# Kernel optimization log

Measured on AMD Instinct MI355X. Metric: run time of the kernel, lower is better.

## Reference

```python
"""Hybrid diffusion / flow-matching backbone trunk: DEPTH layers of parallel head groups.

Each layer: adaLN-modulated pre-RMSNorm -> ONE combined input projection whose columns are
partitioned among four head groups (A windowed GQA with sinks, B bidirectional Hyena order-2
long convolution, C bidirectional chunkwise mLSTM, D differential attention) -> concatenation
-> ONE output projection -> gated residual; then adaLN-modulated pre-RMSNorm -> expert-choice
routed SwiGLU experts -> gated residual. Context tokens form an un-noised prefix passing through
the same weights (modulated by c_ctx, reading only context); latent tokens read context + latent.

Inputs: x (BATCH, SEQ, D_MODEL), c (BATCH, D_MODEL), ctx (BATCH, CTX_LEN, D_MODEL), c_ctx (D_MODEL,),
plus per-layer weights stacked on a leading DEPTH axis. Output: (BATCH, SEQ, D_MODEL).
"""
import math
import jax
import jax.numpy as jnp
from jax import lax
import numpy as np

D_MODEL = 1024
BATCH = 16
SEQ = 4096
DEPTH = 4

CTX_LEN = 256
GRID_W = 64
D_MIX = D_MODEL
GROUP_W = D_MIX // 4
H_A = 4
HKV_A = 2
G_A = H_A // HKV_A
DH_A = GROUP_W // H_A
WINDOW = 128
BLK = 128
HY_W = GROUP_W
HY_ORDER = 2
HY_SHORT = 3
HY_BANDS = 16
HY_EMB = 1 + 2 * HY_BANDS
HY_HID = 64
HY_TARGET = 1e-2
HY_FAST = 0.3
HY_SLOW = 1.5
H_C = 4
DH_C = GROUP_W // H_C
CHUNK_C = 64
H_D = 4
DH_D = GROUP_W // (2 * H_D)
N_EXPERTS = 16
EC_CAPACITY = 2
D_EXPERT = D_MODEL
ROPE_BASE = 10000.0
EPS = 1e-6
NEG = -1e30
IN_SPLITS = (H_A * DH_A, HKV_A * DH_A, HKV_A * DH_A,
             3 * HY_W,
             H_C * DH_C, H_C * DH_C, H_C * DH_C, H_C * DH_C,
             4 * H_C,
             2 * H_D * DH_D, 2 * H_D * DH_D, 2 * H_D * DH_D)
IN_WIDTH = sum(IN_SPLITS)


def _rms(x, g):
    xf = x.astype(jnp.float32)
    y = xf * lax.rsqrt(jnp.mean(xf * xf, axis=-1, keepdims=True) + EPS)
    return y.astype(x.dtype) * g.astype(x.dtype)


def _split_cols(p):
    return jnp.split(p, np.cumsum(IN_SPLITS)[:-1].tolist(), axis=-1)


def _axial_tables(T, dh):
    rows = T // GRID_W
    r = jnp.broadcast_to(jnp.arange(rows, dtype=jnp.float32)[:, None], (rows, GRID_W)).reshape(T)
    col = jnp.broadcast_to(jnp.arange(GRID_W, dtype=jnp.float32)[None, :], (rows, GRID_W)).reshape(T)
    nf = dh // 4
    inv = ROPE_BASE ** (-jnp.arange(nf, dtype=jnp.float32) / nf)
    ang = jnp.stack([r[:, None] * inv, col[:, None] * inv], axis=1)
    return jnp.cos(ang), jnp.sin(ang)


def _rope2d(x, cos, sin):
    nf = x.shape[-1] // 4
    xr = x.reshape(*x.shape[:-1], 2, 2, nf)
    bshape = (x.shape[1],) + (1,) * (x.ndim - 3) + (2, nf)
    c = cos.reshape(bshape).astype(x.dtype)
    s = sin.reshape(bshape).astype(x.dtype)
    a, b = xr[..., 0, :], xr[..., 1, :]
    return jnp.stack([a * c - b * s, b * c + a * s], axis=-2).reshape(x.shape)


def _sink_softmax(s, sink):
    m = jnp.maximum(jnp.max(s, axis=-1, keepdims=True), sink)
    p = jnp.exp(s - m)
    return p / (jnp.sum(p, axis=-1, keepdims=True) + jnp.exp(sink - m))


def _window_gqa(qc, kc, vc, ql, kl, vl, q_gain, k_gain, sink, cos, sin, ctx_out):
    B, T = ql.shape[:2]
    S = kc.shape[1]
    nb = T // BLK
    scale = DH_A ** -0.5
    sink_hg = sink.astype(jnp.float32).reshape(HKV_A, G_A, 1, 1)
    kc = _rms(kc.reshape(B, S, HKV_A, DH_A), k_gain)
    vc = vc.reshape(B, S, HKV_A, DH_A)
    ql = _rope2d(_rms(ql.reshape(B, T, H_A, DH_A), q_gain), cos, sin)
    kl = _rope2d(_rms(kl.reshape(B, T, HKV_A, DH_A), k_gain), cos, sin)
    qb = ql.reshape(B, nb, BLK, HKV_A, G_A, DH_A)

    def windows(t):
        tp = jnp.pad(t, ((0, 0), (BLK, BLK), (0, 0), (0, 0))).reshape(B, nb + 2, BLK, HKV_A, DH_A)
        return jnp.concatenate([tp[:, :-2], tp[:, 1:-1], tp[:, 2:]], axis=2)

    kw = windows(kl)
    vw = windows(vl.reshape(B, T, HKV_A, DH_A))
    kpos = jnp.arange(-BLK, T + BLK).reshape(nb + 2, BLK)
    kpos = jnp.concatenate([kpos[:-2], kpos[1:-1], kpos[2:]], axis=1)
    qpos = jnp.arange(T).reshape(nb, BLK)
    valid = ((jnp.abs(qpos[:, :, None] - kpos[:, None, :]) <= WINDOW)
             & (kpos >= 0)[:, None, :] & (kpos < T)[:, None, :])
    s_loc = jnp.einsum('bnqhgd,bnkhd->bnhgqk', qb, kw).astype(jnp.float32) * scale
    s_loc = jnp.where(valid[None, :, None, None], s_loc, NEG)
    s_ctx = jnp.einsum('bnqhgd,bkhd->bnhgqk', qb, kc).astype(jnp.float32) * scale
    p = _sink_softmax(jnp.concatenate([s_loc, s_ctx], axis=-1), sink_hg).astype(vl.dtype)
    nk = 3 * BLK
    ol = (jnp.einsum('bnhgqk,bnkhd->bnqhgd', p[..., :nk], vw)
          + jnp.einsum('bnhgqk,bkhd->bnqhgd', p[..., nk:], vc)).reshape(B, T, H_A * DH_A)
    oc = None
    if ctx_out:
        qcg = _rms(qc.reshape(B, S, H_A, DH_A), q_gain).reshape(B, S, HKV_A, G_A, DH_A)
        sc = jnp.einsum('bqhgd,bkhd->bhgqk', qcg, kc).astype(jnp.float32) * scale
        pc = _sink_softmax(sc, sink_hg).astype(vc.dtype)
        oc = jnp.einsum('bhgqk,bkhd->bqhgd', pc, vc).reshape(B, S, H_A * DH_A)
    return oc, ol


def _hyena_spectra(L, fw1, fb1, freq, fw2, fb2, fw3):
    f32 = jnp.float32
    t = jnp.linspace(0.0, 1.0, L, dtype=f32)[:, None]
    w = 2.0 * math.pi * jnp.arange(L, dtype=f32)[:, None] / L
    bands = jnp.linspace(1e-4, HY_BANDS - 1, HY_BANDS, dtype=f32)
    z = jnp.concatenate([t, jnp.cos(bands * w), -jnp.sin(bands * w)], axis=-1)
    fr = freq.astype(f32)
    h = jnp.sin(fr * (z @ fw1.astype(f32) + fb1.astype(f32)))
    h = jnp.sin(fr * (h @ fw2.astype(f32) + fb2.astype(f32)))
    h = (h @ fw3.astype(f32)).reshape(L, 2, HY_ORDER, HY_W)
    deltas = jnp.abs(jnp.linspace(math.log(HY_TARGET) / HY_SLOW, math.log(HY_TARGET) / HY_FAST, HY_W, dtype=f32))
    h = h * jnp.exp(-t * deltas)[:, None, None, :]
    two_sided = jnp.concatenate([h[:, 0], jnp.zeros((1, HY_ORDER, HY_W), f32), jnp.flip(h[1:, 1], axis=0)], axis=0)
    two_sided = two_sided * lax.rsqrt(jnp.sum(two_sided * two_sided, axis=0, keepdims=True) + EPS)
    return jnp.fft.rfft(two_sided, axis=0)


def _fftconv(z, spec, bias):
    L = z.shape[1]
    zf = z.astype(jnp.float32)
    y = jnp.fft.irfft(jnp.fft.rfft(zf, n=2 * L, axis=1) * spec, n=2 * L, axis=1)[:, :L]
    return (y + zf * bias.astype(jnp.float32)).astype(z.dtype)


def _hyena_mixer(uc, ul, conv_w, fw1, fb1, freq, fw2, fb2, fw3, bias, ctx_out):
    def run(u):
        L = u.shape[1]
        up = jnp.pad(u, ((0, 0), (1, 1), (0, 0)))
        u = conv_w[0] * up[:, 0:L] + conv_w[1] * up[:, 1:L + 1] + conv_w[2] * up[:, 2:L + 2]
        v, x1, x2 = jnp.split(u, 3, axis=-1)
        spec = _hyena_spectra(L, fw1, fb1, freq, fw2, fb2, fw3)
        z = v
        for n, gate in enumerate((x1, x2)):
            z = gate * _fftconv(z, spec[:, n], bias[n])
        return z
    return (run(uc) if ctx_out else None), run(ul)


def _mlstm_scan(q, k, v, ig, lf, state, emit):
    B, H, T, d = q.shape
    nc = T // CHUNK_C

    def chunks(t):
        return jnp.moveaxis(t.reshape(B, H, nc, CHUNK_C, *t.shape[3:]), 2, 0)

    tril = jnp.tril(jnp.ones((CHUNK_C, CHUNK_C), dtype=bool))

    def step(carry, xs):
        C, n, m = carry
        qc, kc, vc, ic, fc = xs
        b = jnp.cumsum(fc, axis=-1)
        g_end = b[..., -1:] - b + ic
        m_new = jnp.maximum(b[..., -1] + m, jnp.max(g_end, axis=-1))
        w_prev = jnp.exp(b[..., -1] + m - m_new)
        w_tok = jnp.exp(g_end - m_new[..., None])
        C_new = w_prev[..., None, None] * C + jnp.einsum('bhs,bhse,bhsk->bhek', w_tok, vc, kc)
        n_new = w_prev[..., None] * n + jnp.einsum('bhs,bhsk->bhk', w_tok, kc)
        if not emit:
            return (C_new, n_new, m_new), None
        logw = jnp.where(tril, b[..., :, None] - b[..., None, :] + ic[..., None, :], NEG)
        inter = b + m[..., None]
        m_t = jnp.maximum(inter, jnp.max(logw, axis=-1))
        w_in = jnp.exp(inter - m_t)
        s = jnp.einsum('bhtk,bhsk->bhts', qc, kc) * jnp.exp(logw - m_t[..., None])
        num = w_in[..., None] * jnp.einsum('bhek,bhtk->bhte', C, qc) + jnp.einsum('bhts,bhse->bhte', s, vc)
        den = w_in * jnp.einsum('bhk,bhtk->bht', n, qc) + jnp.sum(s, axis=-1)
        h = num / jnp.maximum(jnp.abs(den), jnp.exp(-m_t))[..., None]
        return (C_new, n_new, m_new), h

    carry, hs = lax.scan(step, state, tuple(chunks(t) for t in (q, k, v, ig, lf)))
    if not emit:
        return None, carry
    return jnp.moveaxis(hs, 0, 2).reshape(B, H, T, d), carry


def _mlstm_mixer(pc, pl, b_gate, norm_gain, ctx_out):
    f32 = jnp.float32

    def prep(q, k, v, g):
        B, L = q.shape[:2]

        def heads(t):
            return jnp.swapaxes(t.reshape(B, L, H_C, DH_C), 1, 2).astype(f32)

        gates = jnp.moveaxis(g.reshape(B, L, 4, H_C).astype(f32) + b_gate.astype(f32), 1, -1)
        return heads(q), heads(k) * DH_C ** -0.5, heads(v), gates

    qc, kc, vc, oc_pre, gc = pc
    ql, kl, vl, ol_pre, gl = pl
    Qc, Kc, Vc, Gc = prep(qc, kc, vc, gc)
    Ql, Kl, Vl, Gl = prep(ql, kl, vl, gl)
    B = ql.shape[0]
    s0 = (jnp.zeros((B, H_C, DH_C, DH_C), f32), jnp.zeros((B, H_C, DH_C), f32), jnp.zeros((B, H_C), f32))
    lsig = jax.nn.log_sigmoid

    def flip(t):
        return jnp.flip(t, axis=2)

    hcf, sf = _mlstm_scan(Qc, Kc, Vc, Gc[:, 0], lsig(Gc[:, 2]), s0, ctx_out)
    hlf, _ = _mlstm_scan(Ql, Kl, Vl, Gl[:, 0], lsig(Gl[:, 2]), sf, True)
    hcb, sb = _mlstm_scan(flip(Qc), flip(Kc), flip(Vc), flip(Gc[:, 1]), flip(lsig(Gc[:, 3])), s0, ctx_out)
    hlb, _ = _mlstm_scan(flip(Ql), flip(Kl), flip(Vl), flip(Gl[:, 1]), flip(lsig(Gl[:, 3])), sb, True)

    def out(h, o_pre):
        B_, L = o_pre.shape[:2]
        h = jnp.swapaxes(h, 1, 2)
        o = jax.nn.sigmoid(o_pre.reshape(B_, L, H_C, DH_C).astype(f32))
        return (o * _rms(h, norm_gain)).astype(o_pre.dtype).reshape(B_, L, H_C * DH_C)

    yl = out(hlf + flip(hlb), ol_pre)
    yc = out(hcf + flip(hcb), oc_pre) if ctx_out else None
    return yc, yl


def _diff_attn(qc, kc, vc, ql, kl, vl, q_gain, k_gain, lq1, lk1, lq2, lk2, sub_gain, lam_init, cos, sin, ctx_out):
    B, T = ql.shape[:2]
    S = kc.shape[1]
    nb = T // BLK
    scale = DH_D ** -0.5
    f32 = jnp.float32
    lam = (jnp.exp(jnp.sum(lq1.astype(f32) * lk1.astype(f32)))
           - jnp.exp(jnp.sum(lq2.astype(f32) * lk2.astype(f32))) + lam_init)
    kc = _rms(kc.reshape(B, S, H_D, 2, DH_D), k_gain)
    vc = vc.reshape(B, S, H_D, 2 * DH_D)
    ql = _rope2d(_rms(ql.reshape(B, T, H_D, 2, DH_D), q_gain), cos, sin)
    kl = _rope2d(_rms(kl.reshape(B, T, H_D, 2, DH_D), k_gain), cos, sin)
    k_all = jnp.concatenate([kl, kc], axis=1)
    v_all = jnp.concatenate([vl.reshape(B, T, H_D, 2 * DH_D), vc], axis=1)

    def attend(q, k, v):
        s = jnp.einsum('bqhcd,bkhcd->bhcqk', q, k).astype(f32) * scale
        p = jax.nn.softmax(s, axis=-1)
        a = (p[:, :, 0] - lam * p[:, :, 1]).astype(v.dtype)
        return jnp.einsum('bhqk,bkhe->bqhe', a, v)

    def post(o):
        return (_rms(o, sub_gain) * (1.0 - lam_init)).reshape(*o.shape[:2], H_D * 2 * DH_D)

    qb = jnp.moveaxis(ql.reshape(B, nb, BLK, H_D, 2, DH_D), 1, 0)
    ol = lax.map(lambda q: attend(q, k_all, v_all), qb)
    ol = post(jnp.moveaxis(ol, 0, 1).reshape(B, T, H_D, 2 * DH_D))
    oc = post(attend(_rms(qc.reshape(B, S, H_D, 2, DH_D), q_gain), kc, vc)) if ctx_out else None
    return oc, ol


def _expert_choice_ffn(h, w_router, w_g, w_u, w_d):
    B, T, D = h.shape
    cap = (EC_CAPACITY * T) // N_EXPERTS
    aff = jax.nn.softmax((h @ w_router).astype(jnp.float32), axis=-1)
    gate, idx = lax.top_k(jnp.swapaxes(aff, 1, 2), cap)
    bidx = jnp.arange(B)[:, None, None]
    xe = h[bidx, idx]
    a = jnp.einsum('becd,edf->becf', xe, w_g)
    u = jnp.einsum('becd,edf->becf', xe, w_u)
    y = jnp.einsum('becf,efd->becd', jax.nn.silu(a) * u, w_d) * gate[..., None].astype(h.dtype)
    return jnp.zeros_like(h).at[bidx, idx].add(y)


def setup_inputs(seed: int = 0) -> dict:
    key = jax.random.key(seed)
    ks = iter(list(jax.random.split(key, 48)))
    f32 = jnp.float32

    def nrm(shape, s):
        return jax.random.normal(next(ks), shape, f32) * s

    def gain(shape):
        return 1.0 + nrm(shape, 0.05)

    L, D = DEPTH, D_MODEL
    b_gate = jnp.concatenate([nrm((L, 2, H_C), 0.1),
                              jnp.linspace(3.0, 6.0, H_C, dtype=f32) + nrm((L, 2, H_C), 0.1)], axis=1)
    return {
        'x': nrm((BATCH, SEQ, D), 1.0),
        'c': nrm((BATCH, D), 1.0),
        'ctx': nrm((BATCH, CTX_LEN, D), 1.0),
        'c_ctx': nrm((D,), 1.0),
        'w_ada': nrm((L, D, 6 * D), 0.5 * D ** -0.5),
        'b_ada': nrm((L, 6 * D), 0.02),
        'norm1_g': gain((L, D)),
        'norm2_g': gain((L, D)),
        'w_in': nrm((L, D, IN_WIDTH), D ** -0.5),
        'b_gate': b_gate,
        'a_qnorm': gain((L, DH_A)),
        'a_knorm': gain((L, DH_A)),
        'a_sink': nrm((L, H_A), 0.5),
        'hy_conv': nrm((L, HY_SHORT, 3 * HY_W), HY_SHORT ** -0.5),
        'hy_fw1': nrm((L, HY_EMB, HY_HID), HY_EMB ** -0.5),
        'hy_fb1': nrm((L, HY_HID), 0.02),
        'hy_freq': gain((L, HY_HID)),
        'hy_fw2': nrm((L, HY_HID, HY_HID), HY_HID ** -0.5),
        'hy_fb2': nrm((L, HY_HID), 0.02),
        'hy_fw3': nrm((L, HY_HID, 2 * HY_ORDER * HY_W), HY_HID ** -0.5),
        'hy_bias': nrm((L, HY_ORDER, HY_W), 0.5),
        'ml_norm': gain((L, DH_C)),
        'd_qnorm': gain((L, DH_D)),
        'd_knorm': gain((L, DH_D)),
        'd_lq1': nrm((L, DH_D), 0.1),
        'd_lk1': nrm((L, DH_D), 0.1),
        'd_lq2': nrm((L, DH_D), 0.1),
        'd_lk2': nrm((L, DH_D), 0.1),
        'd_subnorm': gain((L, 2 * DH_D)),
        'w_out': nrm((L, D_MIX, D), D_MIX ** -0.5),
        'w_router': nrm((L, D, N_EXPERTS), D ** -0.5),
        'w_e_gate': nrm((L, N_EXPERTS, D, D_EXPERT), D ** -0.5),
        'w_e_up': nrm((L, N_EXPERTS, D, D_EXPERT), D ** -0.5),
        'w_e_down': nrm((L, N_EXPERTS, D_EXPERT, D), D_EXPERT ** -0.5),
    }


def reference(x, c, ctx, c_ctx, w_ada, b_ada, norm1_g, norm2_g, w_in, b_gate,
              a_qnorm, a_knorm, a_sink,
              hy_conv, hy_fw1, hy_fb1, hy_freq, hy_fw2, hy_fb2, hy_fw3, hy_bias,
              ml_norm, d_qnorm, d_knorm, d_lq1, d_lk1, d_lq2, d_lk2, d_subnorm,
              w_out, w_router, w_e_gate, w_e_up, w_e_down):
    T = x.shape[1]
    cos_a, sin_a = _axial_tables(T, DH_A)
    cos_d, sin_d = _axial_tables(T, DH_D)
    silu_c = jax.nn.silu(c)
    silu_cc = jax.nn.silu(c_ctx)
    for l in range(DEPTH):
        last = l == DEPTH - 1
        ctx_out = not last
        lam_init = 0.8 - 0.6 * math.exp(-0.3 * l)
        mod_l = (silu_c @ w_ada[l] + b_ada[l])[:, None, :]
        mod_c = (silu_cc @ w_ada[l] + b_ada[l])[None, None, :]
        sh1l, sc1l, gt1l, sh2l, sc2l, gt2l = jnp.split(mod_l, 6, axis=-1)
        sh1c, sc1c, gt1c, sh2c, sc2c, gt2c = jnp.split(mod_c, 6, axis=-1)

        hl = _rms(x, norm1_g[l]) * (1.0 + sc1l) + sh1l
        hc = _rms(ctx, norm1_g[l]) * (1.0 + sc1c) + sh1c
        pl = _split_cols(hl @ w_in[l])
        pc = _split_cols(hc @ w_in[l])
        ya_c, ya_l = _window_gqa(pc[0], pc[1], pc[2], pl[0], pl[1], pl[2],
                                 a_qnorm[l], a_knorm[l], a_sink[l], cos_a, sin_a, ctx_out)
        yb_c, yb_l = _hyena_mixer(pc[3], pl[3], hy_conv[l], hy_fw1[l], hy_fb1[l], hy_freq[l],
                                  hy_fw2[l], hy_fb2[l], hy_fw3[l], hy_bias[l], ctx_out)
        yc_c, yc_l = _mlstm_mixer(pc[4:9], pl[4:9], b_gate[l], ml_norm[l], ctx_out)
        yd_c, yd_l = _diff_attn(pc[9], pc[10], pc[11], pl[9], pl[10], pl[11],
                                d_qnorm[l], d_knorm[l], d_lq1[l], d_lk1[l], d_lq2[l], d_lk2[l],
                                d_subnorm[l], lam_init, cos_d, sin_d, ctx_out)
        x = x + gt1l * (jnp.concatenate([ya_l, yb_l, yc_l, yd_l], axis=-1) @ w_out[l])

        x = x + gt2l * _expert_choice_ffn(_rms(x, norm2_g[l]) * (1.0 + sc2l) + sh2l,
                                          w_router[l], w_e_gate[l], w_e_up[l], w_e_down[l])
        if ctx_out:
            ctx = ctx + gt1c * (jnp.concatenate([ya_c, yb_c, yc_c, yd_c], axis=-1) @ w_out[l])
            ctx = ctx + gt2c * _expert_choice_ffn(_rms(ctx, norm2_g[l]) * (1.0 + sc2c) + sh2c,
                                                  w_router[l], w_e_gate[l], w_e_up[l], w_e_down[l])
    return x
```

## Files before the change

### kernel.hip

```cpp
#define DUPMASK 0
#include <hip/hip_runtime.h>
#include <stdint.h>
#include <stdio.h>

typedef unsigned short bf16_t;
typedef short bf16x8 __attribute__((ext_vector_type(8)));
typedef short s16x4 __attribute__((ext_vector_type(4)));
typedef float f32x4 __attribute__((ext_vector_type(4)));
typedef float f32x16 __attribute__((ext_vector_type(16)));
typedef unsigned u32x4 __attribute__((ext_vector_type(4)));
typedef unsigned u32x2 __attribute__((ext_vector_type(2)));
#define LAS __attribute__((address_space(3)))

#define NB 16
#define TL 4096
#define TCX 256
#define DM 1024
#define NROWL 65536
#define NROWC 4096
#define NROW 69632
#define PW 2304
#define INW 3088
#define NEXP 16
#define CAPL 512
#define CAPC 32
#define SLOTS_E 8704
#define NSLOT 139264
#define DEPTH 4
#define NTHR 512
#define LDS_BYTES 155648
#define EPSF 1e-6f
#define LOG2E 1.4426950408889634f

constexpr size_t al256(size_t x) { return (x + 255) & ~size_t(255); }
constexpr size_t WS_BAR   = 0;
constexpr size_t WS_MOD   = al256(WS_BAR + 16384);
constexpr size_t WS_HID2L = al256(WS_MOD + (size_t)17 * 6144 * 4);
constexpr size_t WS_HID2C = al256(WS_HID2L + (size_t)4096 * 64 * 4);
constexpr size_t WS_GATES = al256(WS_HID2C + (size_t)256 * 64 * 4);
constexpr size_t WS_AFF   = al256(WS_GATES + (size_t)NROW * 16 * 4);
constexpr size_t WS_SROW  = al256(WS_AFF + (size_t)NROW * 16 * 4);
constexpr size_t WS_SGATE = al256(WS_SROW + (size_t)NSLOT * 4);
constexpr size_t WS_INV   = al256(WS_SGATE + (size_t)NSLOT * 4);
constexpr size_t WS_MLS   = al256(WS_INV + (size_t)NROW * 16 * 4);
constexpr size_t WS_FBUF  = al256(WS_MLS + (size_t)128 * 68 * 4 * 4);
constexpr size_t WS_CTX   = al256(WS_FBUF + (size_t)256 * 8256 * 2);
constexpr size_t WS_U     = al256(WS_CTX + (size_t)NROWC * DM * 4);
constexpr size_t WS_WOUT  = al256(WS_U + (size_t)(NROW + 3072) * DM * 2);
constexpr size_t WS_WGU   = al256(WS_WOUT + (size_t)DM * DM * 2);
constexpr size_t WS_WD    = al256(WS_WGU + (size_t)NEXP * 2048 * DM * 2);
constexpr size_t WS_P     = al256(WS_WD + (size_t)NEXP * DM * DM * 2);
constexpr size_t WS_UT    = al256(WS_P + (size_t)NROW * PW * 2);
constexpr size_t WS_XE    = al256(WS_UT + (size_t)768 * NROW * 2);
constexpr size_t WS_END   = al256(WS_XE + (size_t)NSLOT * DM * 2);
constexpr size_t WS_HID   = WS_P;
constexpr size_t WS_MLA   = WS_XE;
constexpr size_t WS_YT    = al256(WS_MLA + (size_t)128 * 68 * 4160 * 4);
static_assert(WS_YT + (size_t)256 * NROW * 2 <= WS_END, "alias overflow");
static_assert((size_t)NSLOT * DM * 2 <= (size_t)NROW * PW * 2, "hid alias overflow");

struct Params {
    const float* in[34];
    float* out;
    unsigned char* ws;
};
enum { I_X = 0, I_C, I_CTX, I_CCTX, I_WADA, I_BADA, I_N1G, I_N2G, I_WIN, I_BGATE, I_AQN, I_AKN, I_ASINK, I_HYCONV, I_FW1, I_FB1, I_FREQ, I_FW2, I_FB2, I_FW3,
       I_HYBIAS, I_MLNORM, I_DQN, I_DKN, I_LQ1, I_LK1, I_LQ2, I_LK2, I_DSUB, I_WOUT, I_WROUTER, I_WEG, I_WEU, I_WED };

__device__ __forceinline__ int my_tid() { int t = threadIdx.x; asm volatile("" : "+v"(t)); return t; }
#define GAS __attribute__((address_space(1)))
__device__ __forceinline__ unsigned char* launder_ws(unsigned char* q) { GAS unsigned char* g = (GAS unsigned char*)q; asm volatile("" : "+s"(g)); return (unsigned char*)g; }
__device__ __forceinline__ float bf2f(bf16_t v) { return __uint_as_float((unsigned)v << 16); }
__device__ __forceinline__ bf16_t f2bf(float f) { unsigned u = __float_as_uint(f); u += 0x7fffu + ((u >> 16) & 1u); return (bf16_t)(u >> 16); }
__device__ __forceinline__ unsigned pack_bf16(float lo, float hi) { return (unsigned)f2bf(lo) | ((unsigned)f2bf(hi) << 16); }
__device__ __forceinline__ float bflo(unsigned w) { return __uint_as_float(w << 16); }
__device__ __forceinline__ float bfhi(unsigned w) { return __uint_as_float(w & 0xffff0000u); }
__device__ __forceinline__ float wave_sum(float v) {
#pragma unroll
    for (int o = 32; o >= 1; o >>= 1) v += __shfl_xor(v, o);
    return v;
}
__device__ __forceinline__ float wave_max(float v) {
#pragma unroll
    for (int o = 32; o >= 1; o >>= 1) v = fmaxf(v, __shfl_xor(v, o));
    return v;
}
__device__ __forceinline__ float fast_exp2(float x) { return __builtin_amdgcn_exp2f(x); }
__device__ __forceinline__ float log_sigmoid(float x) { return fminf(x, 0.f) - log1pf(expf(-fabsf(x))); }

#define XB_TMO      128
#define XB_XCNT(j)  (256  + 64 * (j))
#define XB_XSUB(j)  (1280 + 64 * (j))
#define XB_XGEN(j)  (2304 + 64 * (j))
#define XB_TOP      3328
#define XB_TOPGEN   3392
#define XCD_BAR_WORDS 3456
#define XB_SPIN_CAP (1u << 22)

__device__ __forceinline__ unsigned xb_ld(unsigned* p)              { return __hip_atomic_load(p, __ATOMIC_RELAXED, __HIP_MEMORY_SCOPE_AGENT); }
__device__ __forceinline__ unsigned xb_add(unsigned* p, unsigned v) { return __hip_atomic_fetch_add(p, v, __ATOMIC_RELAXED, __HIP_MEMORY_SCOPE_AGENT); }
__device__ __forceinline__ unsigned xb_xcc_id() { return (unsigned)__builtin_amdgcn_s_getreg((3 << 11) | 20) & 0xFu; }
#define XB_SPIN(cond, bar) do { unsigned _sp = 0; while (cond) { __builtin_amdgcn_s_sleep(1); \
    if ((++_sp & 255u) == 0u) { if (xb_ld(&(bar)[XB_TMO])) break; if (_sp > XB_SPIN_CAP) { atomicAdd(&(bar)[XB_TMO], 1u); break; } } } } while (0)

struct XcdBarrier { unsigned* bar; unsigned x; volatile LAS unsigned* st; };

__device__ __forceinline__ XcdBarrier xcd_barrier_post(unsigned* bar, volatile LAS unsigned* st) {
    XcdBarrier b; b.bar = bar; b.x = xb_xcc_id(); b.st = st;
    if (threadIdx.x == 0) (void)xb_add(&bar[XB_XCNT(b.x)], 1u);
    return b;
}
__device__ __forceinline__ void xcd_barrier_complete(unsigned* bar, unsigned x, unsigned& nloc, unsigned& nx) {
    const unsigned G = gridDim.x * gridDim.y * gridDim.z;
    unsigned sum, cnt, mine, sp = 0u;
    for (;;) {
        sum = 0u; cnt = 0u; mine = 0u;
#pragma unroll
        for (unsigned j = 0; j < 16; ++j) { const unsigned c = xb_ld(&bar[XB_XCNT(j)]); sum += c; cnt += (c > 0u) ? 1u : 0u; mine = (j == x) ? c : mine; }
        if (sum == G) break;
        __builtin_amdgcn_s_sleep(1);
        if ((++sp & 255u) == 0u) { if (xb_ld(&bar[XB_TMO])) break; if (sp > XB_SPIN_CAP) { atomicAdd(&bar[XB_TMO], 1u); break; } }
    }
    nloc = mine > 0u ? mine : 1u; nx = cnt > 0u ? cnt : 1u;
}
__device__ __forceinline__ void xcd_barrier(const XcdBarrier& b) {
    asm volatile("s_waitcnt vmcnt(0)" ::: "memory");
    __syncthreads();
    if (threadIdx.x == 0) {
        unsigned* bar = b.bar;
        __builtin_amdgcn_s_waitcnt(0);
        unsigned nloc = b.st[0], nx = b.st[1];
        if (nloc == 0u) { xcd_barrier_complete(bar, b.x, nloc, nx); b.st[0] = nloc; b.st[1] = nx; }
        const unsigned old = xb_add(&bar[XB_XSUB(b.x)], 1u);
        const unsigned gen = old / nloc;
        if (old + 1u == (gen + 1u) * nloc) {
            __builtin_amdgcn_fence(__ATOMIC_RELEASE, "agent");
            asm volatile("s_waitcnt vmcnt(0)" ::: "memory");
            const unsigned og = xb_add(&bar[XB_TOP], 1u);
            const unsigned tg = og / nx;
            if (og + 1u == (tg + 1u) * nx) xb_add(&bar[XB_TOPGEN], 1u);
            else XB_SPIN(xb_ld(&bar[XB_TOPGEN]) == tg, bar);
            __builtin_amdgcn_fence(__ATOMIC_ACQUIRE, "agent");
            xb_add(&bar[XB_XGEN(b.x)], 1u);
            asm volatile("s_waitcnt vmcnt(0)" ::: "memory");
        } else {
            XB_SPIN(xb_ld(&bar[XB_XGEN(b.x)]) == gen, bar);
            __builtin_amdgcn_fence(__ATOMIC_ACQUIRE, "agent");
            asm volatile("s_waitcnt vmcnt(0)" ::: "memory");
        }
    }
    __syncthreads();
}

namespace pg8 {
constexpr int BM = 256, BK = 64, HALF = 128, HTB = HALF * BK * 2, STAGE_BYTES = 8 * HTB, NXCD = 8, WGM = 8;
__host__ __device__ __forceinline__ int lds_byte(int r, int c) { const int st = (r >> 4) * 2 + (c >> 5), rr = r & 15, cc = c & 31, ob = rr * 64 + cc * 2; return st * 1024 + (ob ^ (((ob >> 9) & 1) << 5)); }
__host__ __device__ __forceinline__ void stage_rc(int b, int& R, int& C) { const int st = b / 1024, sb = b % 1024, swz = sb ^ (((sb >> 9) & 1) << 5); R = (st >> 1) * 16 + swz / 64; C = (st & 1) * 32 + (swz % 64) / 2; }
__host__ __device__ __forceinline__ int perm32(int rho) { const int n = rho >> 4, i = rho & 15; return 8 * (i >> 2) + 4 * n + (i & 3); }
struct Unit { int pm, pn; };
struct Gemm { const bf16_t* A; const bf16_t* Bt; int M, N, K; };
__device__ __forceinline__ unsigned cvt_pk_bf16(float lo, float hi) { unsigned r; asm volatile("v_cvt_pk_bf16_f32 %0, %1, %2" : "=v"(r) : "v"(lo), "v"(hi)); return r; }

__device__ __forceinline__ void static_unit(int L, int nM, int nN, int& pm, int& pn) {
    const int nwg = nM * nN; int wgid = L;
    { const int q = nwg / NXCD, r = nwg % NXCD, xcd = wgid % NXCD, off = wgid / NXCD; wgid = (xcd < r ? xcd * (q + 1) : r * (q + 1) + (xcd - r) * q) + off; }
    const int nig = WGM * nN, gid = wgid / nig, fm = gid * WGM, gsz = (nM - fm) < WGM ? (nM - fm) : WGM;
    pm = fm + ((wgid % nig) % gsz); pn = (wgid % nig) / gsz;
}

template <class Epi, class Sched>
__device__ __forceinline__ void gemm_phase(LAS unsigned char* lds, const Gemm g, const Sched& S, const Epi& E) {
    const int tid = my_tid(), wid = __builtin_amdgcn_readfirstlane(tid >> 6), lane = tid & 63, wr = wid >> 2, wc = wid & 3, fr = lane & 15, fq = lane >> 4;
    const int K = g.K, nt = K / BK;
    unsigned voffA[2], voffB[2];
#pragma unroll
    for (int i = 0; i < 2; ++i) { int R, C; stage_rc(tid * 16 + i * 8192, R, C); const int Rb = Epi::PERM ? ((R & ~31) + perm32(R & 31)) : R;
        voffA[i] = (unsigned)(R * K + C) * 2u; voffB[i] = (unsigned)(Rb * K + C) * 2u; }
    const size_t kstep = (size_t)(BK * 2);
    const size_t hstep = (size_t)HALF * K * 2;
    const size_t tstep = 2 * hstep;
    const unsigned ldsw = (unsigned)wid * 1024u;
    const int aoff = lds_byte(wr * 64 + fr, fq * 8), boff = lds_byte(wc * 32 + fr, fq * 8);
#define PG8_SA(b, h) (((b) * 2 + (h)) * HTB)
#define PG8_SB(b, h) ((4 + (b) * 2 + (h)) * HTB)
#define PG8_STAGE(bufoff, gbase, voff) do { _Pragma("unroll") for (int _i = 0; _i < 2; ++_i) \
        __builtin_amdgcn_global_load_lds((const unsigned*)((const char*)(gbase) + (voff)[_i]), (LAS unsigned*)(lds + (bufoff) + ldsw + _i * 8192), 16, 0, 0); } while (0)
#define PG8_LDA(dst, b, h) do { _Pragma("unroll") for (int m = 0; m < 4; ++m) _Pragma("unroll") for (int k = 0; k < 2; ++k) dst[m][k] = *(const LAS bf16x8*)(lds + PG8_SA(b, h) + aoff + m * 2048 + k * 1024); } while (0)
#define PG8_LDB(dst, b, h) do { _Pragma("unroll") for (int n = 0; n < 2; ++n) _Pragma("unroll") for (int k = 0; k < 2; ++k) dst[n][k] = *(const LAS bf16x8*)(lds + PG8_SB(b, h) + boff + n * 2048 + k * 1024); } while (0)
#define PG8_MMA(ai, bj, At, Bt) do { __builtin_amdgcn_s_setprio(1); _Pragma("unroll") for (int m = 0; m < 4; ++m) _Pragma("unroll") for (int n = 0; n < 2; ++n) _Pragma("unroll") for (int k = 0; k < 2; ++k) \
        acc[ai][bj][m][n] = __builtin_amdgcn_mfma_f32_16x16x32_bf16(Bt[n][k], At[m][k], acc[ai][bj][m][n], 0, 0, 0); __builtin_amdgcn_s_setprio(0); } while (0)
#define PG8_WAIT_V(n) asm volatile("s_waitcnt vmcnt(" #n ")" ::: "memory")
#define PG8_WAIT_L(n) asm volatile("s_waitcnt lgkmcnt(" #n ")" ::: "memory")
#define PG8_BAR __builtin_amdgcn_s_barrier()
#define PG8_SCHED __builtin_amdgcn_sched_barrier(0)
    Unit cur, nxt; int ui = 0;
    if (!S.next(0, cur)) return;
    f32x4 acc[2][2][4][2];
#pragma unroll
    for (int a = 0; a < 2; ++a)
#pragma unroll
        for (int b = 0; b < 2; ++b)
#pragma unroll
            for (int m = 0; m < 4; ++m)
#pragma unroll
                for (int n = 0; n < 2; ++n) acc[a][b][m][n] = (f32x4){0.f, 0.f, 0.f, 0.f};
    bf16x8 At[4][2], B0[2][2], B1[2][2];
    const char* cA = (const char*)g.A + (size_t)cur.pm * tstep; const char* cB = (const char*)g.Bt + (size_t)cur.pn * tstep;
    PG8_STAGE(PG8_SB(0, 0), cB, voffB); PG8_STAGE(PG8_SA(0, 0), cA, voffA); PG8_STAGE(PG8_SB(0, 1), cB + hstep, voffB); PG8_STAGE(PG8_SA(0, 1), cA + hstep, voffA);
    if (wr == 1) PG8_BAR;
    PG8_WAIT_V(4); PG8_BAR;
    PG8_STAGE(PG8_SB(1, 0), cB + kstep, voffB); PG8_STAGE(PG8_SA(1, 0), cA + kstep, voffA); PG8_STAGE(PG8_SB(1, 1), cB + hstep + kstep, voffB);
    PG8_WAIT_V(6); PG8_BAR;
    for (;;) {
        const bool has_next = S.next(ui + 1, nxt);
        const char* nA = has_next ? (const char*)g.A + (size_t)nxt.pm * tstep : cA; const char* nB = has_next ? (const char*)g.Bt + (size_t)nxt.pn * tstep : cB;
        for (int t = 0; t < nt; t += 2) {
            const bool last = (t == nt - 2);
            const char* a1 = cA + (size_t)(t + 1) * kstep;
            const char* a2 = last ? nA : cA + (size_t)(t + 2) * kstep; const char* b2 = last ? nB : cB + (size_t)(t + 2) * kstep;
            const char* a3 = a2 + kstep; const char* b3 = b2 + kstep;
            PG8_LDB(B0, 0, 0); PG8_SCHED; PG8_LDA(At, 0, 0); PG8_STAGE(PG8_SA(1, 1), a1 + hstep, voffA);
            PG8_WAIT_L(8); PG8_BAR; PG8_WAIT_L(0); PG8_MMA(0, 0, At, B0); PG8_BAR; PG8_SCHED;
            PG8_LDB(B1, 0, 1); PG8_STAGE(PG8_SB(0, 0), b2, voffB);
            PG8_BAR; PG8_WAIT_L(0); PG8_MMA(0, 1, At, B1); PG8_BAR;
            PG8_LDA(At, 0, 1); PG8_STAGE(PG8_SA(0, 0), a2, voffA);
            PG8_BAR; PG8_WAIT_L(0); PG8_MMA(1, 0, At, B0); PG8_BAR; PG8_SCHED;
            PG8_STAGE(PG8_SB(0, 1), b2 + hstep, voffB);
            PG8_WAIT_V(6); PG8_BAR; PG8_MMA(1, 1, At, B1); PG8_BAR;
            PG8_LDB(B0, 1, 0); PG8_SCHED; PG8_LDA(At, 1, 0); PG8_STAGE(PG8_SA(0, 1), a2 + hstep, voffA);
            PG8_WAIT_L(8); PG8_BAR; PG8_WAIT_L(0); PG8_MMA(0, 0, At, B0); PG8_BAR; PG8_SCHED;
            PG8_LDB(B1, 1, 1); PG8_STAGE(PG8_SB(1, 0), b3, voffB);
            PG8_BAR; PG8_WAIT_L(0); PG8_MMA(0, 1, At, B1); PG8_BAR;
            PG8_LDA(At, 1, 1); PG8_STAGE(PG8_SA(1, 0), a3, voffA);
            PG8_BAR; PG8_WAIT_L(0); PG8_MMA(1, 0, At, B0); PG8_BAR; PG8_SCHED;
            PG8_STAGE(PG8_SB(1, 1), b3 + hstep, voffB);
            PG8_WAIT_V(6); PG8_BAR; PG8_MMA(1, 1, At, B1); PG8_BAR;
        }
        E(acc, cur, wr, wc, fr, fq);
        if (!has_next) break;
#pragma unroll
        for (int a = 0; a < 2; ++a)
#pragma unroll
            for (int b = 0; b < 2; ++b)
#pragma unroll
                for (int m = 0; m < 4; ++m)
#pragma unroll
                    for (int n = 0; n < 2; ++n) acc[a][b][m][n] = (f32x4){0.f, 0.f, 0.f, 0.f};
        cur = nxt; cA = nA; cB = nB; ++ui;
    }
    PG8_WAIT_V(0);
    if (wr == 0) PG8_BAR;
    PG8_BAR;
#undef PG8_SA
#undef PG8_SB
#undef PG8_STAGE
#undef PG8_LDA
#undef PG8_LDB
#undef PG8_MMA
#undef PG8_WAIT_V
#undef PG8_WAIT_L
#undef PG8_BAR
#undef PG8_SCHED
}
}
using pg8::Unit;
struct InProjOrder { int G, c;
    __device__ __forceinline__ bool next(int i, Unit& u) const {
        const int L = i * G + c; if (L >= 3264) return false;
        int pm, pn;
        if (L < 2448) { pg8::static_unit(L, 272, 9, pm, pn); u.pm = pm; u.pn = 272 + pn; }
        else { pg8::static_unit(L - 2448, 3, 272, pm, pn); u.pm = 281 + pm; u.pn = pn; }
        return true; } };
struct OutProjOrder { int G, c;
    __device__ __forceinline__ bool next(int i, Unit& u) const {
        const int L = i * G + c; if (L >= 1088) return false;
        pg8::static_unit(L, 272, 4, u.pm, u.pn); return true; } };
struct GateUpOrder { int G, c;
    __device__ __forceinline__ bool next(int i, Unit& u) const {
        const int L = i * G + c; if (L >= 4352) return false;
        const int e = L / 272; int pm, pn; pg8::static_unit(L - e * 272, 34, 8, pm, pn); u.pm = e * 34 + pm; u.pn = e * 8 + pn; return true; } };
struct DownOrder { int G, c;
    __device__ __forceinline__ bool next(int i, Unit& u) const {
        const int L = i * G + c; if (L >= 2176) return false;
        const int e = L / 136; int pm, pn; pg8::static_unit(L - e * 136, 34, 4, pm, pn); u.pm = e * 34 + pm; u.pn = e * 4 + pn; return true; } };

struct EpiInProj { static constexpr bool PERM = true; bf16_t* P; bf16_t* UT;
    __device__ __forceinline__ void operator()(const f32x4 (&acc)[2][2][4][2], const Unit& u, int wr, int wc, int fr, int fq) const {
        bf16_t* base; int ldc, rt, ct;
        if (u.pn >= 272) { base = P; ldc = PW; rt = u.pm; ct = u.pn - 272; } else { base = UT; ldc = NROW; rt = u.pm - 281; ct = u.pn; }
        const int row0 = rt * 256 + wr * 64 + fr, col0 = ct * 256 + wc * 32 + 8 * fq;
#pragma unroll
        for (int ai = 0; ai < 2; ++ai)
#pragma unroll
            for (int m = 0; m < 4; ++m) { bf16_t* rowp = base + (size_t)(row0 + ai * 128 + m * 16) * ldc + col0;
#pragma unroll
                for (int bj = 0; bj < 2; ++bj) { const f32x4 v0 = acc[ai][bj][m][0], v1 = acc[ai][bj][m][1];
                    u32x4 w; w.x = pg8::cvt_pk_bf16(v0[0], v0[1]); w.y = pg8::cvt_pk_bf16(v0[2], v0[3]); w.z = pg8::cvt_pk_bf16(v1[0], v1[1]); w.w = pg8::cvt_pk_bf16(v1[2], v1[3]);
                    *(u32x4*)(rowp + bj * 128) = w; } }
    } };
__device__ __forceinline__ float silu_mul(float g, float u) { return g * u * __builtin_amdgcn_rcpf(1.0f + fast_exp2(-g * LOG2E)); }
struct EpiGU { static constexpr bool PERM = true; bf16_t* HID;
    __device__ __forceinline__ void operator()(const f32x4 (&acc)[2][2][4][2], const Unit& u, int wr, int wc, int fr, int fq) const {
        const int row0 = u.pm * 256 + wr * 64 + fr, col0 = (u.pn & 7) * 128 + wc * 32 + 8 * fq;
#pragma unroll
        for (int ai = 0; ai < 2; ++ai)
#pragma unroll
            for (int m = 0; m < 4; ++m) { bf16_t* rowp = HID + (size_t)(row0 + ai * 128 + m * 16) * DM + col0;
                const f32x4 g0 = acc[ai][0][m][0], g1 = acc[ai][0][m][1], u0 = acc[ai][1][m][0], u1 = acc[ai][1][m][1];
                u32x4 w; w.x = pg8::cvt_pk_bf16(silu_mul(g0[0], u0[0]), silu_mul(g0[1], u0[1])); w.y = pg8::cvt_pk_bf16(silu_mul(g0[2], u0[2]), silu_mul(g0[3], u0[3]));
                w.z = pg8::cvt_pk_bf16(silu_mul(g1[0], u1[0]), silu_mul(g1[1], u1[1])); w.w = pg8::cvt_pk_bf16(silu_mul(g1[2], u1[2]), silu_mul(g1[3], u1[3]));
                *(u32x4*)rowp = w; }
    } };
struct EpiDown { static constexpr bool PERM = true; bf16_t* Y; const float* sgate;
    __device__ __forceinline__ void operator()(const f32x4 (&acc)[2][2][4][2], const Unit& u, int wr, int wc, int fr, int fq) const {
        const int row0 = u.pm * 256 + wr * 64 + fr, col0 = (u.pn & 3) * 256 + wc * 32 + 8 * fq;
#pragma unroll
        for (int ai = 0; ai < 2; ++ai)
#pragma unroll
            for (int m = 0; m < 4; ++m) { const int r = row0 + ai * 128 + m * 16; const float gt = sgate[r]; bf16_t* rowp = Y + (size_t)r * DM + col0;
#pragma unroll
                for (int bj = 0; bj < 2; ++bj) { const f32x4 v0 = acc[ai][bj][m][0] * gt, v1 = acc[ai][bj][m][1] * gt;
                    u32x4 w; w.x = pg8::cvt_pk_bf16(v0[0], v0[1]); w.y = pg8::cvt_pk_bf16(v0[2], v0[3]); w.z = pg8::cvt_pk_bf16(v1[0], v1[1]); w.w = pg8::cvt_pk_bf16(v1[2], v1[3]);
                    *(u32x4*)(rowp + bj * 128) = w; } }
    } };
struct EpiOut { static constexpr bool PERM = false; const float* srcL; const float* srcC; float* dstL; float* dstC; const float* MOD;
    __device__ __forceinline__ void operator()(const f32x4 (&acc)[2][2][4][2], const Unit& u, int wr, int wc, int fr, int fq) const {
        const float* src; float* dst; const float* gt; int rbase;
        if (u.pm < 256) { src = srcL; dst = dstL; rbase = u.pm * 256; gt = MOD + (size_t)(u.pm >> 4) * 6144 + 2048; }
        else { src = srcC; dst = dstC; rbase = (u.pm - 256) * 256; gt = MOD + (size_t)16 * 6144 + 2048; }
        const int row0 = rbase + wr * 64 + fr, col0 = u.pn * 256 + wc * 32 + 4 * fq;
        f32x4 gv[2][2];
#pragma unroll
        for (int bj = 0; bj < 2; ++bj)
#pragma unroll
            for (int n = 0; n < 2; ++n) gv[bj][n] = *(const f32x4*)(gt + col0 + bj * 128 + n * 16);
#pragma unroll
        for (int ai = 0; ai < 2; ++ai)
#pragma unroll
            for (int m = 0; m < 4; ++m) { const size_t off = (size_t)(row0 + ai * 128 + m * 16) * DM + col0;
#pragma unroll
                for (int bj = 0; bj < 2; ++bj)
#pragma unroll
                    for (int n = 0; n < 2; ++n) { const f32x4 s = *(const f32x4*)(src + off + bj * 128 + n * 16);
                        *(f32x4*)(dst + off + bj * 128 + n * 16) = s + gv[bj][n] * acc[ai][bj][m][n]; } }
    } };

__device__ __forceinline__ f32x16 mma32(const bf16_t* A, int lda, const bf16_t* Bt, int ldb, int K, f32x16 acc, int lane) {
    const int r = lane & 31, h = lane >> 5;
    const bf16_t* ap = A + r * lda + 8 * h; const bf16_t* bp = Bt + r * ldb + 8 * h;
    for (int k = 0; k < K; k += 16) {
        const bf16x8 a = *(const bf16x8*)(ap + k); const bf16x8 b = *(const bf16x8*)(bp + k);
        acc = __builtin_amdgcn_mfma_f32_32x32x16_bf16(a, b, acc, 0, 0, 0);
    }
    return acc;
}
#define CROW(reg, lane) (((reg) & 3) + 8 * ((reg) >> 2) + 4 * ((lane) >> 5))
typedef short v4i16_t __attribute__((ext_vector_type(4)));
__device__ __forceinline__ s16x4 tr_read(const LAS unsigned char* ptr) { return __builtin_bit_cast(s16x4, __builtin_amdgcn_ds_read_tr16_b64_v4i16((LAS v4i16_t*)ptr)); }
__device__ __forceinline__ void transpose_tile(unsigned char* smem, const float* __restrict__ src, int src_ld, int src_col0, int k0, bf16_t* __restrict__ dst, int n0) {
    float* tile = (float*)smem;
    const int t = my_tid();
#pragma unroll
    for (int p = 0; p < 2; ++p) {
        const int j = (t >> 4) + 32 * p;
        const float4 v = *(const float4*)(src + (size_t)(k0 + j) * src_ld + src_col0 + (t & 15) * 4);
        float* d = tile + j * 65 + (t & 15) * 4; d[0] = v.x; d[1] = v.y; d[2] = v.z; d[3] = v.w;
    }
    __syncthreads();
    { const int i = t >> 3, kc = (t & 7) * 8;
      u32x4 w;
      w.x = pack_bf16(tile[(kc + 0) * 65 + i], tile[(kc + 1) * 65 + i]); w.y = pack_bf16(tile[(kc + 2) * 65 + i], tile[(kc + 3) * 65 + i]);
      w.z = pack_bf16(tile[(kc + 4) * 65 + i], tile[(kc + 5) * 65 + i]); w.w = pack_bf16(tile[(kc + 6) * 65 + i], tile[(kc + 7) * 65 + i]);
      *(u32x4*)(dst + (size_t)(n0 + i) * DM + k0 + kc) = w; }
    __syncthreads();
}

__device__ __forceinline__ void phase_W(const Params& p, int l, unsigned char* smem) {
    unsigned char* ws = launder_ws(p.ws);
    const int tid = my_tid(), G = gridDim.x, bid = blockIdx.x;
    { int4* inv4 = (int4*)(ws + WS_INV); const int n4 = NROW * 16 / 4;
      for (int i = bid * NTHR + tid; i < n4; i += G * NTHR) inv4[i] = make_int4(-1, -1, -1, -1); }
    const float* w_in = p.in[I_WIN] + (size_t)l * DM * INW;
    const float* w_out = p.in[I_WOUT] + (size_t)l * DM * DM;
    const float* weg = p.in[I_WEG] + (size_t)l * NEXP * DM * DM;
    const float* weu = p.in[I_WEU] + (size_t)l * NEXP * DM * DM;
    const float* wed = p.in[I_WED] + (size_t)l * NEXP * DM * DM;
    bf16_t* WinT = (bf16_t*)(ws + WS_U) + (size_t)NROW * DM;
    bf16_t* WoutT = (bf16_t*)(ws + WS_WOUT);
    bf16_t* WguT = (bf16_t*)(ws + WS_WGU);
    bf16_t* WdT = (bf16_t*)(ws + WS_WD);
    const int N_IN = 768, N_OUT = 256, N_GU = 8192, N_D = 4096, N_ADA = 96, N_HID = 544;
    const int total = N_IN + N_OUT + N_GU + N_D + N_ADA + N_HID;
    for (int it = bid; it < total; it += G) {
        int x = it;
        if (x < N_IN) { const int nt = x >> 4, kt = x & 15, n0 = nt * 64;
            int sc; if (n0 < 512) sc = n0; else if (n0 < 1536) sc = n0 + 768; else if (n0 < 2304) sc = n0 + 784; else sc = n0 - 1792;
            transpose_tile(smem, w_in, INW, sc, kt * 64, WinT, n0); continue; }
        x -= N_IN;
        if (x < N_OUT) { const int nt = x >> 4, kt = x & 15; transpose_tile(smem, w_out, DM, nt * 64, kt * 64, WoutT, nt * 64); continue; }
        x -= N_OUT;
        if (x < N_GU) { const int e = x >> 9, r = x & 511, nt = r >> 4, kt = r & 15, n0 = nt * 64;
            const int j = n0 >> 8, rr = n0 & 255;
            const float* src = (rr < 128 ? weg : weu) + (size_t)e * DM * DM;
            const int sc = j * 128 + (rr & 127);
            transpose_tile(smem, src, DM, sc, kt * 64, WguT + (size_t)e * 2048 * DM, n0); continue; }
        x -= N_GU;
        if (x < N_D) { const int e = x >> 8, r = x & 255, nt = r >> 4, kt = r & 15;
            transpose_tile(smem, wed + (size_t)e * DM * DM, DM, nt * 64, kt * 64, WdT + (size_t)e * DM * DM, nt * 64); continue; }
        x -= N_D;
        if (x < N_ADA) {
            const int n0 = x * 64;
            float* sv = (float*)smem;
            float* red = sv + 17 * 1024;
            const float* c = p.in[I_C]; const float* cc = p.in[I_CCTX];
            for (int idx = tid; idx < 17 * 1024; idx += NTHR) { const int r = idx >> 10, k = idx & 1023; const float v = r < 16 ? c[r * 1024 + k] : cc[k]; sv[idx] = v / (1.0f + expf(-v)); }
            __syncthreads();
            const int w = tid >> 6, lane = tid & 63;
            float acc[17];
#pragma unroll
            for (int r = 0; r < 17; ++r) acc[r] = 0.f;
            const float* wa = p.in[I_WADA] + (size_t)l * DM * 6144 + n0 + lane;
#pragma unroll 2
            for (int k = 128 * w; k < 128 * w + 128; ++k) { const float wv = wa[(size_t)k * 6144];
#pragma unroll
                for (int r = 0; r < 17; ++r) acc[r] += sv[r * 1024 + k] * wv; }
#pragma unroll
            for (int r = 0; r < 17; ++r) red[(w * 17 + r) * 64 + lane] = acc[r];
            __syncthreads();
            float* MOD = (float*)(ws + WS_MOD); const float* ba = p.in[I_BADA] + (size_t)l * 6144;
            for (int idx = tid; idx < 17 * 64; idx += NTHR) { const int r = idx >> 6, j = idx & 63; float s = ba[n0 + j];
#pragma unroll
                for (int ww = 0; ww < 8; ++ww) s += red[(ww * 17 + r) * 64 + j];
                MOD[(size_t)r * 6144 + n0 + j] = s; }
            __syncthreads();
            continue; }
        x -= N_ADA;
        {
            const bool isc = x >= 512; const int L = isc ? 256 : 4096; const int lagbase = (isc ? x - 512 : x) * 8;
            float* zf = (float*)smem;
            float* h1s = zf + 8 * 36;
            const int li = tid >> 6, j = tid & 63, lag = lagbase + li;
            if (j < 33) { float v;
                if (j == 0) v = (float)lag / (float)(L - 1);
                else { const int bi = (j - 1) & 15; const float band = 1e-4f + (float)bi * ((15.0f - 1e-4f) / 15.0f); const float w = 6.283185307179586f * (float)lag / (float)L; const float a = band * w;
                       v = (j <= 16) ? cosf(a) : -sinf(a); }
                zf[li * 36 + j] = v; }
            __syncthreads();
            const float* fw1 = p.in[I_FW1] + (size_t)l * 33 * 64; const float* fb1 = p.in[I_FB1] + l * 64; const float* fr = p.in[I_FREQ] + l * 64;
            const float* fw2 = p.in[I_FW2] + (size_t)l * 64 * 64; const float* fb2 = p.in[I_FB2] + l * 64;
            float a = fb1[j];
#pragma unroll 3
            for (int i = 0; i < 33; ++i) a += zf[li * 36 + i] * fw1[i * 64 + j];
            h1s[li * 64 + j] = sinf(fr[j] * a);
            __syncthreads();
            float a2 = fb2[j];
#pragma unroll 4
            for (int i = 0; i < 64; ++i) a2 += h1s[li * 64 + i] * fw2[i * 64 + j];
            float* H2 = (float*)(ws + (isc ? WS_HID2C : WS_HID2L));
            H2[(size_t)lag * 64 + j] = sinf(fr[j] * a2);
            __syncthreads();
        }
    }
}

template <int WHICH>
__device__ __forceinline__ void phase_norm(const Params& p, int l, unsigned char* smem) {
    unsigned char* ws = launder_ws(p.ws);
    const int tid = my_tid(), lane = tid & 63, wave = tid >> 6;
    float* Wg = (float*)smem;
    for (int idx = tid; idx < 16384; idx += NTHR) { const int k = idx >> 4, j = idx & 15;
        Wg[j * 1024 + k] = (WHICH == 1) ? p.in[I_WIN][(size_t)l * DM * INW + (size_t)k * INW + 2304 + j] : p.in[I_WROUTER][(size_t)l * DM * 16 + k * 16 + j]; }
    __syncthreads();
    const float* gain = p.in[WHICH == 1 ? I_N1G : I_N2G] + (size_t)l * DM;
    const float* MOD = (const float*)(ws + WS_MOD);
    bf16_t* U = (bf16_t*)(ws + WS_U);
    float* outv = (float*)(ws + (WHICH == 1 ? WS_GATES : WS_AFF));
    const float* xl = (WHICH == 1 && l == 0) ? p.in[I_X] : p.out;
    const float* xc = (WHICH == 1 && l == 0) ? p.in[I_CTX] : (const float*)(ws + WS_CTX);
    for (int row = blockIdx.x * 8 + wave; row < NROW; row += gridDim.x * 8) {
        const float* src = row < NROWL ? xl + (size_t)row * DM : xc + (size_t)(row - NROWL) * DM;
        const float* mod = MOD + (size_t)(row < NROWL ? (row >> 12) : 16) * 6144 + (WHICH == 1 ? 0 : 3072);
        float ss = 0.f;
#pragma unroll
        for (int i = 0; i < 4; ++i) { const float4 v = *(const float4*)(src + 256 * i + 4 * lane); ss += v.x * v.x + v.y * v.y + v.z * v.z + v.w * v.w; }
        ss = wave_sum(ss);
        const float inv = rsqrtf(ss * (1.0f / 1024.0f) + EPSF);
        float part[16];
#pragma unroll
        for (int j = 0; j < 16; ++j) part[j] = 0.f;
#pragma unroll 1
        for (int i = 0; i < 4; ++i) { const int k = 256 * i + 4 * lane;
            const float4 v = *(const float4*)(src + k);
            const float4 g = *(const float4*)(gain + k), sh = *(const float4*)(mod + k), sc = *(const float4*)(mod + 1024 + k);
            float4 h; h.x = v.x * inv * g.x * (1.f + sc.x) + sh.x; h.y = v.y * inv * g.y * (1.f + sc.y) + sh.y; h.z = v.z * inv * g.z * (1.f + sc.z) + sh.z; h.w = v.w * inv * g.w * (1.f + sc.w) + sh.w;
            u32x2 w; w.x = pack_bf16(h.x, h.y); w.y = pack_bf16(h.z, h.w);
            *(u32x2*)(U + (size_t)row * DM + k) = w;
#pragma unroll
            for (int j = 0; j < 16; ++j) { const float4 wv = *(const float4*)(Wg + j * 1024 + k); part[j] += h.x * wv.x + h.y * wv.y + h.z * wv.z + h.w * wv.w; } }
        float v8[8], v4[4], v2[2], v1;
        { const bool up = (lane & 32) != 0;
#pragma unroll
          for (int j = 0; j < 8; ++j) { const float send = up ? part[j] : part[8 + j], keep = up ? part[8 + j] : part[j]; v8[j] = keep + __shfl_xor(send, 32); } }
        { const bool up = (lane & 16) != 0;
#pragma unroll
          for (int j = 0; j < 4; ++j) { const float send = up ? v8[j] : v8[4 + j], keep = up ? v8[4 + j] : v8[j]; v4[j] = keep + __shfl_xor(send, 16); } }
        { const bool up = (lane & 8) != 0;
#pragma unroll
          for (int j = 0; j < 2; ++j) { const float send = up ? v4[j] : v4[2 + j], keep = up ? v4[2 + j] : v4[j]; v2[j] = keep + __shfl_xor(send, 8); } }
        { const bool up = (lane & 4) != 0; const float send = up ? v2[0] : v2[1], keep = up ? v2[1] : v2[0]; v1 = keep + __shfl_xor(send, 4); }
        v1 += __shfl_xor(v1, 2); v1 += __shfl_xor(v1, 1);
        const int jx = ((lane >> 5) & 1) * 8 + ((lane >> 4) & 1) * 4 + ((lane >> 3) & 1) * 2 + ((lane >> 2) & 1);
        float val = v1;
        if (WHICH == 2) { const float mx = wave_max(v1); const float e = expf(v1 - mx); const float sum = wave_sum(e) * 0.25f; val = e / sum; }
        if ((lane & 3) == 0) outv[(size_t)row * 16 + jx] = val;
    }
    __syncthreads();
}

__device__ __forceinline__ void phase_prep(const Params& p, int l, unsigned char* smem) {
    unsigned char* ws = launder_ws(p.ws);
    const int tid = my_tid(), lane = tid & 63, wave = tid >> 6;
    float2* ropeA = (float2*)smem;
    float2* ropeD = ropeA + 64 * 16;
    for (int idx = tid; idx < 64 * 16; idx += NTHR) { const int pos = idx >> 4, f = idx & 15; const float inv = powf(10000.0f, -(float)f / 16.0f); float s, c; sincosf((float)pos * inv, &s, &c); ropeA[idx] = make_float2(c, s); }
    for (int idx = tid; idx < 64 * 8; idx += NTHR) { const int pos = idx >> 3, f = idx & 7; const float inv = powf(10000.0f, -(float)f / 8.0f); float s, c; sincosf((float)pos * inv, &s, &c); ropeD[idx] = make_float2(c, s); }
    __syncthreads();
    bf16_t* P = (bf16_t*)(ws + WS_P);
    const float* aqn = p.in[I_AQN] + l * 64; const float* akn = p.in[I_AKN] + l * 64;
    const float* dqn = p.in[I_DQN] + l * 32; const float* dkn = p.in[I_DKN] + l * 32;
    for (int row = blockIdx.x * 8 + wave; row < NROW; row += gridDim.x * 8) {
        const bool lat = row < NROWL; const int t = row & 4095; const int prow = t >> 6, pcol = t & 63;
        bf16_t* pr = P + (size_t)row * PW;
        {
            const int vec = min(lane >> 3, 5), ch = lane & 7; const bool act = lane < 48;
            bf16_t* ptr = pr + vec * 64 + ch * 8;
            const u32x4 raw = *(const u32x4*)ptr;
            float x[8]; x[0] = bflo(raw.x); x[1] = bfhi(raw.x); x[2] = bflo(raw.y); x[3] = bfhi(raw.y); x[4] = bflo(raw.z); x[5] = bfhi(raw.z); x[6] = bflo(raw.w); x[7] = bfhi(raw.w);
            float ss = 0.f;
#pragma unroll
            for (int i = 0; i < 8; ++i) ss += x[i] * x[i];
            ss += __shfl_xor(ss, 1); ss += __shfl_xor(ss, 2); ss += __shfl_xor(ss, 4);
            const float inv = rsqrtf(ss * (1.0f / 64.0f) + EPSF);
            const float* gn = (vec < 4 ? aqn : akn) + ch * 8;
            const float qs = vec < 4 ? 0.125f * LOG2E : 1.0f;
            const int axis = ch >> 2, half = (ch >> 1) & 1; const int pos = axis == 0 ? prow : pcol;
            float o[8];
#pragma unroll
            for (int i = 0; i < 8; ++i) { const float y = x[i] * inv * gn[i]; const float pr2 = __shfl_xor(y, 2);
                if (lat) { const float2 cs = ropeA[pos * 16 + 8 * (ch & 1) + i]; o[i] = (half == 0 ? y * cs.x - pr2 * cs.y : y * cs.x + pr2 * cs.y) * qs; } else o[i] = y * qs; }
            if (act) { u32x4 w; w.x = pack_bf16(o[0], o[1]); w.y = pack_bf16(o[2], o[3]); w.z = pack_bf16(o[4], o[5]); w.w = pack_bf16(o[6], o[7]); *(u32x4*)ptr = w; }
        }
        {
            const int vec = lane >> 2, ch = lane & 3;
            bf16_t* ptr = pr + 1536 + vec * 32 + ch * 8;
            const u32x4 raw = *(const u32x4*)ptr;
            float x[8]; x[0] = bflo(raw.x); x[1] = bfhi(raw.x); x[2] = bflo(raw.y); x[3] = bfhi(raw.y); x[4] = bflo(raw.z); x[5] = bfhi(raw.z); x[6] = bflo(raw.w); x[7] = bfhi(raw.w);
            float ss = 0.f;
#pragma unroll
            for (int i = 0; i < 8; ++i) ss += x[i] * x[i];
            ss += __shfl_xor(ss, 1); ss += __shfl_xor(ss, 2);
            const float inv = rsqrtf(ss * (1.0f / 32.0f) + EPSF);
            const float* gn = (vec < 8 ? dqn : dkn) + ch * 8;
            const float qs = vec < 8 ? 0.17677669529663687f * LOG2E : 1.0f;
            const int axis = ch >> 1, half = ch & 1; const int pos = axis == 0 ? prow : pcol;
            float o[8];
#pragma unroll
            for (int i = 0; i < 8; ++i) { const float y = x[i] * inv * gn[i]; const float pr2 = __shfl_xor(y, 1);
                if (lat) { const float2 cs = ropeD[pos * 8 + i]; o[i] = (half == 0 ? y * cs.x - pr2 * cs.y : y * cs.x + pr2 * cs.y) * qs; } else o[i] = y * qs; }
            u32x4 w; w.x = pack_bf16(o[0], o[1]); w.y = pack_bf16(o[2], o[3]); w.z = pack_bf16(o[4], o[5]); w.w = pack_bf16(o[6], o[7]); *(u32x4*)ptr = w;
        }
    }
    __syncthreads();
}
__device__ __forceinline__ int block_excl_scan(int v, int* sbuf  , int& total) {
    const int tid = my_tid(), lane = tid & 63, wave = tid >> 6;
    int inc = v;
#pragma unroll
    for (int o = 1; o < 64; o <<= 1) { const int n = __shfl_up(inc, o); if (lane >= o) inc += n; }
    __syncthreads();
    if (lane == 63) sbuf[wave] = inc;
    __syncthreads();
    int pre = 0, tot = 0;
#pragma unroll
    for (int w = 0; w < 8; ++w) { const int s = sbuf[w]; if (w < wave) pre += s; tot += s; }
    total = tot;
    return pre + inc - v;
}

__device__ __forceinline__ void phase_topk(const Params& p, unsigned char* smem) {
    unsigned char* ws = launder_ws(p.ws);
    const int tid = my_tid();
    unsigned* keys = (unsigned*)smem;
    int* hist = (int*)(keys + 4096);
    int* sb = hist + 256;
    int* ctl = sb + 16;
    const float* AFF = (const float*)(ws + WS_AFF);
    int* SROW = (int*)(ws + WS_SROW); float* SGATE = (float*)(ws + WS_SGATE); int* INV = (int*)(ws + WS_INV);
    for (int it = blockIdx.x; it < 512; it += gridDim.x) {
        const int kind = it >> 8, b = (it >> 4) & 15, e = it & 15;
        const int N = kind ? 256 : 4096, K = kind ? CAPC : CAPL;
        const int rowbase = kind ? NROWL + b * 256 : b * 4096;
        const int slotbase = e * SLOTS_E + (kind ? 8192 + b * CAPC : b * CAPL);
        for (int i = tid; i < N; i += NTHR) keys[i] = __float_as_uint(AFF[(size_t)(rowbase + i) * 16 + e]);
        unsigned prefix = 0, mask = 0; int need = K;
        for (int pass = 3; pass >= 0; --pass) {
            const int shift = 8 * pass;
            if (tid < 256) hist[tid] = 0;
            __syncthreads();
            for (int i = tid; i < N; i += NTHR) { const unsigned k = keys[i]; if ((k & mask) == prefix) atomicAdd(&hist[(k >> shift) & 255], 1); }
            __syncthreads();
            if (tid < 64) {
                const int b0 = 255 - 4 * tid; const int h0 = hist[b0], h1 = hist[b0 - 1], h2 = hist[b0 - 2], h3 = hist[b0 - 3];
                const int tot4 = h0 + h1 + h2 + h3; int inc = tot4;
#pragma unroll
                for (int o = 1; o < 64; o <<= 1) { const int n = __shfl_up(inc, o); if (tid >= o) inc += n; }
                const int exc = inc - tot4;
                const bool hit = (exc < need) && (inc >= need);
                if (hit) { int cum = exc, d = b0;
                    if (cum + h0 >= need) d = b0; else { cum += h0; if (cum + h1 >= need) d = b0 - 1; else { cum += h1; if (cum + h2 >= need) d = b0 - 2; else { cum += h2; d = b0 - 3; } } }
                    ctl[0] = d; ctl[1] = need - cum; } }
            __syncthreads();
            prefix |= (unsigned)ctl[0] << shift; mask |= 255u << shift; need = ctl[1];
            __syncthreads();
        }
        const unsigned T = prefix;
        int cg = 0, ce = 0; unsigned k8[8];
#pragma unroll
        for (int j = 0; j < 8; ++j) { const int i = tid * 8 + j; const unsigned k = (i < N) ? keys[i] : 0u; k8[j] = k; cg += (i < N && k > T) ? 1 : 0; ce += (i < N && k == T) ? 1 : 0; }
        int totg, tote;
        int pg = block_excl_scan(cg, sb, totg);
        int pe = block_excl_scan(ce, sb, tote);
#pragma unroll
        for (int j = 0; j < 8; ++j) { const int i = tid * 8 + j; if (i < N) { const unsigned k = k8[j]; int pos = -1;
                if (k > T) pos = pg++; else if (k == T) { if (pe < need) pos = totg + pe; ++pe; }
                if (pos >= 0) { const int s = slotbase + pos; const int row = rowbase + i; SROW[s] = row; SGATE[s] = __uint_as_float(k); INV[(size_t)row * 16 + e] = s; } } }
        __syncthreads();
    }
}

__device__ __forceinline__ void phase_gather(const Params& p) {
    unsigned char* ws = launder_ws(p.ws);
    const int lane = my_tid() & 63, wave = my_tid() >> 6;
    const int* SROW = (const int*)(ws + WS_SROW);
    const bf16_t* U = (const bf16_t*)(ws + WS_U); bf16_t* XE = (bf16_t*)(ws + WS_XE);
    for (int s = blockIdx.x * 8 + wave; s < NSLOT; s += gridDim.x * 8) {
        const int row = SROW[s];
        const u32x4* src = (const u32x4*)(U + (size_t)row * DM); u32x4* dst = (u32x4*)(XE + (size_t)s * DM);
        const u32x4 a = src[lane], b = src[64 + lane];
        dst[lane] = a; dst[64 + lane] = b;
    }
}

__device__ __forceinline__ void phase_combine(const Params& p) {
    unsigned char* ws = launder_ws(p.ws);
    const int lane = my_tid() & 63, wave = my_tid() >> 6;
    const int* INV = (const int*)(ws + WS_INV);
    const bf16_t* YS = (const bf16_t*)(ws + WS_XE);
    const float* MOD = (const float*)(ws + WS_MOD);
    for (int row = blockIdx.x * 8 + wave; row < NROW; row += gridDim.x * 8) {
        const int myinv = INV[(size_t)row * 16 + (lane & 15)];
        float acc[16];
#pragma unroll
        for (int j = 0; j < 16; ++j) acc[j] = 0.f;
        for (int e = 0; e < 16; ++e) { const int s = __shfl(myinv, e);
            if (s >= 0) {
#pragma unroll
                for (int i = 0; i < 2; ++i) { const u32x4 w = *(const u32x4*)(YS + (size_t)s * DM + 512 * i + 8 * lane);
                    acc[8 * i + 0] += bflo(w.x); acc[8 * i + 1] += bfhi(w.x); acc[8 * i + 2] += bflo(w.y); acc[8 * i + 3] += bfhi(w.y);
                    acc[8 * i + 4] += bflo(w.z); acc[8 * i + 5] += bfhi(w.z); acc[8 * i + 6] += bflo(w.w); acc[8 * i + 7] += bfhi(w.w); } } }
        float* x = row < NROWL ? p.out + (size_t)row * DM : (float*)(ws + WS_CTX) + (size_t)(row - NROWL) * DM;
        const float* gt = MOD + (size_t)(row < NROWL ? (row >> 12) : 16) * 6144 + 5120;
#pragma unroll
        for (int i = 0; i < 2; ++i)
#pragma unroll
            for (int h = 0; h < 2; ++h) { const int k = 512 * i + 8 * lane + 4 * h;
                float4 xv = *(float4*)(x + k); const float4 g = *(const float4*)(gt + k);
                xv.x += g.x * acc[8 * i + 4 * h + 0]; xv.y += g.y * acc[8 * i + 4 * h + 1]; xv.z += g.z * acc[8 * i + 4 * h + 2]; xv.w += g.w * acc[8 * i + 4 * h + 3];
                *(float4*)(x + k) = xv; }
    }
}
struct AttnItem { int qrow0, qpos0, qcol, kcol, vcol, ycol; int nt0, krow0, kpos0, masked; int nt1, krow1; float M2, sink2, lam, postscale; const float* subgain; };
#define FA_LD 72

template <int NC>
__device__ __forceinline__ void fattn_item(const bf16_t* __restrict__ P, bf16_t* __restrict__ Y, const AttnItem& it, unsigned char* smem) {
    constexpr int KS = (NC == 2) ? 2 : 4;
    const int tid = my_tid(), lane = tid & 63, w = tid >> 6, h = lane >> 5, lq = lane & 31;
    bf16_t* Kb = (bf16_t*)smem;
    bf16_t* Vb = Kb + 2 * 64 * FA_LD;
    const LAS unsigned char* vlds = (const LAS unsigned char*)(smem) + 2 * 64 * FA_LD * 2;
    bf16x8 qf[NC][KS];
    { const bf16_t* qp = P + (size_t)(it.qrow0 + 32 * w + lq) * PW + it.qcol + 8 * h;
#pragma unroll
      for (int c = 0; c < NC; ++c)
#pragma unroll
          for (int s = 0; s < KS; ++s) qf[c][s] = *(const bf16x8*)(qp + 32 * c + 16 * s); }
    f32x16 O[NC][2]; float lsum[NC];
#pragma unroll
    for (int c = 0; c < NC; ++c) { lsum[c] = 0.f;
#pragma unroll
        for (int dt = 0; dt < 2; ++dt)
#pragma unroll
            for (int r = 0; r < 16; ++r) O[c][dt][r] = 0.f; }
    const int ntot = it.nt0 + it.nt1;
    const int ldkey = tid >> 3, ldch = tid & 7;
    const int vlane = ((4 * h + ((lane & 15) >> 2)) * FA_LD + 16 * ((lane >> 4) & 1) + 4 * (lane & 3)) * 2;
    u32x4 kreg, vreg;
    { const int krow = it.nt0 > 0 ? it.krow0 : it.krow1; const bf16_t* kp = P + (size_t)(krow + ldkey) * PW;
      kreg = *(const u32x4*)(kp + it.kcol + ldch * 8); vreg = *(const u32x4*)(kp + it.vcol + ldch * 8); }
    __syncthreads();
    *(u32x4*)(Kb + ldkey * FA_LD + ldch * 8) = kreg; *(u32x4*)(Vb + ldkey * FA_LD + ldch * 8) = vreg;
    __syncthreads();
    const int qpos = it.qpos0 + 32 * w + lq;
    for (int kt = 0; kt < ntot; ++kt) {
        const int buf = kt & 1;
        int kpos = 0; bool msk = false;
        if (kt < it.nt0) { kpos = it.kpos0 + 64 * kt; msk = it.masked != 0; }
        if (kt + 1 < ntot) { const int k2 = kt + 1; const int krow = k2 < it.nt0 ? it.krow0 + 64 * k2 : it.krow1 + 64 * (k2 - it.nt0);
            const bf16_t* kp = P + (size_t)(krow + ldkey) * PW; kreg = *(const u32x4*)(kp + it.kcol + ldch * 8); vreg = *(const u32x4*)(kp + it.vcol + ldch * 8); }
        bool skip = false;
        if (msk) { const int q0 = it.qpos0 + 32 * w; skip = (kpos > q0 + 31 + 128) || (kpos + 63 < q0 - 128); }
        if (!skip) {
            const bf16_t* kb = Kb + buf * 64 * FA_LD; const LAS unsigned char* vb = vlds + buf * 64 * FA_LD * 2 + vlane;
#pragma unroll
            for (int sub = 0; sub < 2; ++sub) {
                unsigned pk[NC][2][4];
#pragma unroll
                for (int c = 0; c < NC; ++c) {
                    f32x16 S;
#pragma unroll
                    for (int r = 0; r < 16; ++r) S[r] = -it.M2;
#pragma unroll
                    for (int s = 0; s < KS; ++s) { const bf16x8 a = *(const bf16x8*)(kb + (32 * sub + lq) * FA_LD + 32 * c + 16 * s + 8 * h);
                        S = __builtin_amdgcn_mfma_f32_32x32x16_bf16(a, qf[c][s], S, 0, 0, 0); }
                    float pv[16];
#pragma unroll
                    for (int r = 0; r < 16; ++r) { pv[r] = fast_exp2(S[r]);
                        if (NC == 1) { if (msk) { const int d = qpos - (kpos + 32 * sub + CROW(r, lane)); if (d > 128 || d < -128) pv[r] = 0.f; } } }
#pragma unroll
                    for (int r = 0; r < 16; ++r) lsum[c] += pv[r];
#pragma unroll
                    for (int s = 0; s < 2; ++s)
#pragma unroll
                        for (int jj = 0; jj < 4; ++jj) pk[c][s][jj] = pg8::cvt_pk_bf16(pv[8 * s + 2 * jj], pv[8 * s + 2 * jj + 1]);
                }
#pragma unroll
                for (int s = 0; s < 2; ++s)
#pragma unroll
                    for (int dt = 0; dt < 2; ++dt) {
                        const s16x4 lo = tr_read(vb + (32 * sub + 16 * s) * FA_LD * 2 + 64 * dt), hi = tr_read(vb + (32 * sub + 16 * s + 8) * FA_LD * 2 + 64 * dt);
                        const bf16x8 a = __builtin_shufflevector(lo, hi, 0, 1, 2, 3, 4, 5, 6, 7);
#pragma unroll
                        for (int c = 0; c < NC; ++c) { u32x4 bw; bw.x = pk[c][s][0]; bw.y = pk[c][s][1]; bw.z = pk[c][s][2]; bw.w = pk[c][s][3];
                            O[c][dt] = __builtin_amdgcn_mfma_f32_32x32x16_bf16(a, __builtin_bit_cast(bf16x8, bw), O[c][dt], 0, 0, 0); }
                    }
            }
        }
        if (kt + 1 < ntot) { bf16_t* kd = Kb + (buf ^ 1) * 64 * FA_LD; bf16_t* vd = Vb + (buf ^ 1) * 64 * FA_LD;
            *(u32x4*)(kd + ldkey * FA_LD + ldch * 8) = kreg; *(u32x4*)(vd + ldkey * FA_LD + ldch * 8) = vreg; }
        __syncthreads();
    }
    float linv[NC];
#pragma unroll
    for (int c = 0; c < NC; ++c) { const float l = lsum[c] + __shfl_xor(lsum[c], 32); linv[c] = (NC == 1) ? 1.0f / (l + fast_exp2(it.sink2 - it.M2)) : 1.0f / l; }
    bf16_t* yp = Y + (size_t)(it.qrow0 + 32 * w + lq) * DM + it.ycol + 4 * h;
    if (NC == 1) {
#pragma unroll
        for (int dt = 0; dt < 2; ++dt)
#pragma unroll
            for (int g = 0; g < 4; ++g) { u32x2 wv; wv.x = pg8::cvt_pk_bf16(O[0][dt][4 * g] * linv[0], O[0][dt][4 * g + 1] * linv[0]); wv.y = pg8::cvt_pk_bf16(O[0][dt][4 * g + 2] * linv[0], O[0][dt][4 * g + 3] * linv[0]);
                *(u32x2*)(yp + 32 * dt + 8 * g) = wv; }
    } else {
        const float a1 = it.lam * linv[NC - 1];
        float ss = 0.f;
#pragma unroll
        for (int dt = 0; dt < 2; ++dt)
#pragma unroll
            for (int r = 0; r < 16; ++r) { const float v = O[0][dt][r] * linv[0] - a1 * O[NC - 1][dt][r]; O[0][dt][r] = v; ss += v * v; }
        ss += __shfl_xor(ss, 32);
        const float rinv = rsqrtf(ss * (1.0f / 64.0f) + EPSF) * it.postscale;
        const float* sg = it.subgain + 4 * h;
#pragma unroll
        for (int dt = 0; dt < 2; ++dt)
#pragma unroll
            for (int g = 0; g < 4; ++g) { const float4 gg = *(const float4*)(sg + 32 * dt + 8 * g);
                u32x2 wv; wv.x = pg8::cvt_pk_bf16(O[0][dt][4 * g] * rinv * gg.x, O[0][dt][4 * g + 1] * rinv * gg.y); wv.y = pg8::cvt_pk_bf16(O[0][dt][4 * g + 2] * rinv * gg.z, O[0][dt][4 * g + 3] * rinv * gg.w);
                *(u32x2*)(yp + 32 * dt + 8 * g) = wv; }
    }
}

__device__ __forceinline__ float max_abs_vec(const float* g, int n) { float m = 0.f; for (int i = 0; i < n; ++i) m = fmaxf(m, fabsf(g[i])); return m; }

__device__ __forceinline__ void phase_attnA(const Params& p, int l, unsigned char* smem) {
    unsigned char* ws = launder_ws(p.ws);
    const bf16_t* P = (const bf16_t*)(ws + WS_P); bf16_t* Y = (bf16_t*)(ws + WS_U);
    const float bound = 8.0f * LOG2E * 1.02f * max_abs_vec(p.in[I_AQN] + l * 64, 64) * max_abs_vec(p.in[I_AKN] + l * 64, 64);
    for (int x = blockIdx.x; x < 1088; x += gridDim.x) {
        AttnItem it; it.subgain = nullptr; it.lam = 0.f; it.postscale = 1.f;
        int b, h, n;
        if (x < 1024) { b = x >> 6; h = (x >> 4) & 3; n = x & 15;
            const int lo = max(0, 256 * n - 128), hi = min(TL, 256 * n + 384);
            it.qrow0 = b * TL + 256 * n; it.qpos0 = 256 * n; it.nt0 = (hi - lo) >> 6; it.krow0 = b * TL + lo; it.kpos0 = lo; it.masked = 1; }
        else { const int y = x - 1024; b = y >> 2; h = y & 3;
            it.qrow0 = NROWL + b * TCX; it.qpos0 = 0; it.nt0 = 0; it.krow0 = 0; it.kpos0 = 0; it.masked = 0; }
        it.nt1 = 4; it.krow1 = NROWL + b * TCX;
        it.qcol = h * 64; it.kcol = 256 + (h >> 1) * 64; it.vcol = 384 + (h >> 1) * 64; it.ycol = h * 64;
        it.sink2 = p.in[I_ASINK][l * 4 + h] * LOG2E; it.M2 = fmaxf(bound, it.sink2);
        fattn_item<1>(P, Y, it, smem);
    }
}
__device__ __forceinline__ void phase_attnD(const Params& p, int l, unsigned char* smem) {
    unsigned char* ws = launder_ws(p.ws);
    const bf16_t* P = (const bf16_t*)(ws + WS_P); bf16_t* Y = (bf16_t*)(ws + WS_U);
    const float bound = 5.656854249f * LOG2E * 1.02f * max_abs_vec(p.in[I_DQN] + l * 32, 32) * max_abs_vec(p.in[I_DKN] + l * 32, 32);
    float d1 = 0.f, d2 = 0.f;
    for (int i = 0; i < 32; ++i) { d1 += p.in[I_LQ1][l * 32 + i] * p.in[I_LK1][l * 32 + i]; d2 += p.in[I_LQ2][l * 32 + i] * p.in[I_LK2][l * 32 + i]; }
    const float lam_init = 0.8f - 0.6f * expf(-0.3f * (float)l);
    const float lam = expf(d1) - expf(d2) + lam_init;
    for (int x = blockIdx.x; x < 1088; x += gridDim.x) {
        AttnItem it; it.subgain = p.in[I_DSUB] + l * 64; it.lam = lam; it.postscale = 1.0f - lam_init; it.sink2 = 0.f; it.M2 = bound;
        int b, h, n;
        if (x < 1024) { b = x >> 6; h = (x >> 4) & 3; n = x & 15;
            it.qrow0 = b * TL + 256 * n; it.qpos0 = 0; it.nt0 = 64; it.krow0 = b * TL; it.kpos0 = 0; it.masked = 0; }
        else { const int y = x - 1024; b = y >> 2; h = y & 3;
            it.qrow0 = NROWL + b * TCX; it.qpos0 = 0; it.nt0 = 0; it.krow0 = 0; it.kpos0 = 0; it.masked = 0; }
        it.nt1 = 4; it.krow1 = NROWL + b * TCX;
        it.qcol = 1536 + h * 64; it.kcol = 1792 + h * 64; it.vcol = 2048 + h * 64; it.ycol = 768 + h * 64;
        fattn_item<2>(P, Y, it, smem);
    }
}

#define HY_ZROWS 4160
#define HY_FLEN 8256
#define HY_OFF_F (HY_ZROWS * 32)
#define HY_OFF_MISC (HY_OFF_F + HY_FLEN * 2)

__device__ __forceinline__ void hy_kloop(const LAS unsigned char* zs, const LAS bf16_t* fs, int w, int lane, f32x4 (&acc)[4][8]) {
    const int i = lane & 15, q = lane >> 4, qq = (lane & 15) >> 2, pp = lane & 3;
    const LAS bf16_t* ap = fs + (4096 - 512 * w + 8 * q - 8 * i);
    const LAS unsigned char* bp = zs + (8 * q + qq) * 32 + pp * 8;
    for (int ks = 0; ks < 129; ++ks) {
        bf16x8 a[4];
#pragma unroll
        for (int m = 0; m < 4; ++m) a[m] = *(const LAS bf16x8*)(ap + 32 * ks - 128 * m);
#pragma unroll
        for (int r = 0; r < 8; ++r) {
            const s16x4 lo = tr_read(bp + (32 * ks + r) * 32), hi = tr_read(bp + (32 * ks + r) * 32 + 128);
            const bf16x8 b = __builtin_shufflevector(lo, hi, 0, 1, 2, 3, 4, 5, 6, 7);
#pragma unroll
            for (int m = 0; m < 4; ++m) acc[m][r] = __builtin_amdgcn_mfma_f32_16x16x32_bf16(a[m], b, acc[m][r], 0, 0, 0);
        }
    }
}
__device__ __forceinline__ float hy_sconv(const bf16_t* u, int t, int T, float c0, float c1, float c2) {
    const int tm = t > 0 ? t - 1 : 0, tp = t < T - 1 ? t + 1 : T - 1;
    const float um = bf2f(u[tm]), u0 = bf2f(u[t]), up = bf2f(u[tp]);
    return (t > 0 ? c0 : 0.f) * um + c1 * u0 + (t < T - 1 ? c2 : 0.f) * up;
}
__device__ __forceinline__ void hy_gate8(const bf16_t* ub  , int t0, float c0, float c1, float c2, float (&g)[8]) {
    const u32x4 raw = *(const u32x4*)ub; const float hl = bf2f(ub[-1]), hr = bf2f(ub[8]);
    float x[10];
    x[0] = t0 > 0 ? hl : 0.f; x[9] = t0 + 8 < 4096 ? hr : 0.f;
    x[1] = bflo(raw.x); x[2] = bfhi(raw.x); x[3] = bflo(raw.y); x[4] = bfhi(raw.y); x[5] = bflo(raw.z); x[6] = bfhi(raw.z); x[7] = bflo(raw.w); x[8] = bfhi(raw.w);
#pragma unroll
    for (int e = 0; e < 8; ++e) g[e] = c0 * x[e] + c1 * x[e + 1] + c2 * x[e + 2];
}
__device__ __forceinline__ float block_sum(float v, float* red  ) {
    v = wave_sum(v);
    __syncthreads();
    if ((my_tid() & 63) == 0) red[my_tid() >> 6] = v;
    __syncthreads();
    float s = 0.f;
#pragma unroll
    for (int w = 0; w < 8; ++w) s += red[w];
    return s;
}

__device__ __forceinline__ void phase_hyena(const Params& p, int l, unsigned char* smem) {
    unsigned char* ws = launder_ws(p.ws);
    const int tid = my_tid(), lane = tid & 63, w = tid >> 6;
    LAS unsigned char* lds = (LAS unsigned char*)smem;
    bf16_t* Zs = (bf16_t*)smem; bf16_t* Fs = (bf16_t*)(smem + HY_OFF_F);
    float* fw3c = (float*)(smem + HY_OFF_MISC);
    float* red = fw3c + 256;
    float* HT = (float*)smem;
    const bf16_t* UT = (const bf16_t*)(ws + WS_UT);
    bf16_t* YT = (bf16_t*)(ws + WS_YT);
    const float* H2L = (const float*)(ws + WS_HID2L); const float* H2C = (const float*)(ws + WS_HID2C);
    const float* fw3 = p.in[I_FW3] + (size_t)l * 64 * 1024;
    const float* cw = p.in[I_HYCONV] + (size_t)l * 3 * 768;
    const float da = logf(1e-2f) / 1.5f, db = logf(1e-2f) / 0.3f;
    for (int c = blockIdx.x; c < 256; c += gridDim.x) {
        bf16_t* FB = (bf16_t*)(ws + WS_FBUF) + (size_t)c * HY_FLEN;
        const float delta = fabsf(da + (float)c * ((db - da) / 255.0f));
        const float bias0 = p.in[I_HYBIAS][l * 512 + c], bias1 = p.in[I_HYBIAS][l * 512 + 256 + c];
        __syncthreads();
        if (tid < 256) fw3c[tid] = fw3[(size_t)(tid & 63) * 1024 + (tid >> 6) * 256 + c];
        __syncthreads();
        float ss0 = 0.f, ss1 = 0.f;
        for (int lag = tid; lag < 4096; lag += NTHR) {
            const float4* hr = (const float4*)(H2L + (size_t)lag * 64);
            float a0 = 0.f, a1 = 0.f, a2 = 0.f, a3 = 0.f;
#pragma unroll
            for (int k4 = 0; k4 < 16; ++k4) { const float4 h = hr[k4];
                a0 += h.x * fw3c[4 * k4] + h.y * fw3c[4 * k4 + 1] + h.z * fw3c[4 * k4 + 2] + h.w * fw3c[4 * k4 + 3];
                a1 += h.x * fw3c[64 + 4 * k4] + h.y * fw3c[64 + 4 * k4 + 1] + h.z * fw3c[64 + 4 * k4 + 2] + h.w * fw3c[64 + 4 * k4 + 3];
                a2 += h.x * fw3c[128 + 4 * k4] + h.y * fw3c[128 + 4 * k4 + 1] + h.z * fw3c[128 + 4 * k4 + 2] + h.w * fw3c[128 + 4 * k4 + 3];
                a3 += h.x * fw3c[192 + 4 * k4] + h.y * fw3c[192 + 4 * k4 + 1] + h.z * fw3c[192 + 4 * k4 + 2] + h.w * fw3c[192 + 4 * k4 + 3]; }
            const float dec = expf(-((float)lag / 4095.0f) * delta);
            a0 *= dec; a1 *= dec; a2 *= dec; a3 *= dec;
            HT[lag] = a0; HT[4096 + lag] = a1; HT[8192 + lag] = a2; HT[12288 + lag] = a3;
            ss0 += a0 * a0 + (lag >= 1 ? a2 * a2 : 0.f); ss1 += a1 * a1 + (lag >= 1 ? a3 * a3 : 0.f);
        }
        ss0 = block_sum(ss0, red); ss1 = block_sum(ss1, red);
        const float n0 = rsqrtf(ss0 + EPSF), n1 = rsqrtf(ss1 + EPSF);
        for (int x = tid; x < HY_FLEN; x += NTHR) { const int d = 4128 - x; float f0 = 0.f, f1 = 0.f;
            if (d >= 0 && d <= 4095) { f0 = HT[d] * n0; f1 = HT[4096 + d] * n1; } else if (d < 0 && d >= -4095) { f0 = HT[8192 - d] * n0; f1 = HT[12288 - d] * n1; }
            Fs[x] = f2bf(f0); FB[x] = f2bf(f1); }
        __syncthreads();
        for (int idx = tid; idx < 1024; idx += NTHR) { const int rr = idx >> 4; Zs[(rr < 32 ? rr : 4096 + rr) * 16 + (idx & 15)] = 0; }
        { const bf16_t* u = UT + (size_t)c * NROW; const float v0 = cw[c], v1 = cw[768 + c], v2 = cw[1536 + c];
#pragma unroll 2
          for (int idx = tid; idx < 8192; idx += NTHR) { const int b = idx >> 9, t0 = (idx & 511) * 8;
              float g[8]; hy_gate8(u + b * 4096 + t0, t0, v0, v1, v2, g);
#pragma unroll
              for (int i = 0; i < 8; ++i) Zs[(t0 + i + 32) * 16 + b] = f2bf(g[i]); } }
        __syncthreads();
        f32x4 acc[4][8];
#pragma unroll
        for (int m = 0; m < 4; ++m)
#pragma unroll
            for (int r = 0; r < 8; ++r) acc[m][r] = (f32x4){0.f, 0.f, 0.f, 0.f};
        hy_kloop(lds, (const LAS bf16_t*)(lds + HY_OFF_F), w, lane, acc);
        { int lo = lane, wo = w; asm volatile("" : "+v"(lo), "+v"(wo));
          const float g0 = cw[256 + c], g1 = cw[768 + 256 + c], g2 = cw[1536 + 256 + c];
          const int tb0 = 512 * wo + 32 * (lo >> 4);
          const bf16_t* u1 = UT + (size_t)(256 + c) * NROW + (lo & 15) * 4096 + tb0;
          const bf16_t* zp = Zs + (tb0 + 32) * 16 + (lo & 15);
#pragma unroll
          for (int m = 0; m < 4; ++m)
#pragma unroll
              for (int j = 0; j < 4; ++j) { float g[8]; hy_gate8(u1 + 128 * m + 8 * j, tb0 + 128 * m + 8 * j, g0, g1, g2, g);
#pragma unroll
                  for (int r = 0; r < 8; ++r) { const float z = bf2f(zp[(128 * m + r + 8 * j) * 16]); acc[m][r][j] = g[r] * (acc[m][r][j] + bias0 * z); }
                  asm volatile("" ::: "memory"); } }
        __syncthreads();
        { int lo = lane, wo = w; asm volatile("" : "+v"(lo), "+v"(wo));
          bf16_t* zp = Zs + (512 * wo + 32 * (lo >> 4) + 32) * 16 + (lo & 15);
#pragma unroll
          for (int m = 0; m < 4; ++m)
#pragma unroll
              for (int r = 0; r < 8; ++r) {
#pragma unroll
                  for (int j = 0; j < 4; ++j) zp[(128 * m + r + 8 * j) * 16] = f2bf(acc[m][r][j]);
                  asm volatile("" ::: "memory"); } }
        for (int x = tid; x < HY_FLEN / 8; x += NTHR) ((u32x4*)Fs)[x] = ((const u32x4*)FB)[x];
        __syncthreads();
#pragma unroll
        for (int m = 0; m < 4; ++m)
#pragma unroll
            for (int r = 0; r < 8; ++r) acc[m][r] = (f32x4){0.f, 0.f, 0.f, 0.f};
        hy_kloop(lds, (const LAS bf16_t*)(lds + HY_OFF_F), w, lane, acc);
        { int lo = lane, wo = w; asm volatile("" : "+v"(lo), "+v"(wo));
          const float e0 = cw[512 + c], e1 = cw[768 + 512 + c], e2 = cw[1536 + 512 + c];
          const int tb0 = 512 * wo + 32 * (lo >> 4);
          const bf16_t* u2 = UT + (size_t)(512 + c) * NROW + (lo & 15) * 4096 + tb0;
          bf16_t* yo = YT + (size_t)c * NROW + (lo & 15) * 4096 + tb0;
          const bf16_t* zp = Zs + (tb0 + 32) * 16 + (lo & 15);
#pragma unroll
          for (int m = 0; m < 4; ++m)
#pragma unroll
              for (int j = 0; j < 4; ++j) { float g[8]; hy_gate8(u2 + 128 * m + 8 * j, tb0 + 128 * m + 8 * j, e0, e1, e2, g);
#pragma unroll
                  for (int r = 0; r < 8; ++r) { const float z1 = bf2f(zp[(128 * m + r + 8 * j) * 16]); g[r] = g[r] * (acc[m][r][j] + bias1 * z1); }
                  u32x4 o; o.x = pack_bf16(g[0], g[1]); o.y = pack_bf16(g[2], g[3]); o.z = pack_bf16(g[4], g[5]); o.w = pack_bf16(g[6], g[7]);
                  *(u32x4*)(yo + 128 * m + 8 * j) = o;
                  asm volatile("" ::: "memory"); } }
        __syncthreads();
        {   float* HTc = (float*)smem;
            const float v0 = cw[c], v1 = cw[768 + c], v2 = cw[1536 + c], g0 = cw[256 + c], g1 = cw[768 + 256 + c], g2 = cw[1536 + 256 + c], e0 = cw[512 + c], e1 = cw[768 + 512 + c], e2 = cw[1536 + 512 + c];
            float* Zc = HTc + 1024;
            float* Z1c = Zc + 4096;
            float t0 = 0.f, t1 = 0.f;
            if (tid < 256) { const int lag = tid; const float* hr = H2C + (size_t)lag * 64; float a0 = 0.f, a1 = 0.f, a2 = 0.f, a3 = 0.f;
                for (int k = 0; k < 64; ++k) { const float h = hr[k]; a0 += h * fw3c[k]; a1 += h * fw3c[64 + k]; a2 += h * fw3c[128 + k]; a3 += h * fw3c[192 + k]; }
                const float dec = expf(-((float)lag / 255.0f) * delta);
                a0 *= dec; a1 *= dec; a2 *= dec; a3 *= dec;
                HTc[lag] = a0; HTc[256 + lag] = a1; HTc[512 + lag] = a2; HTc[768 + lag] = a3;
                t0 = a0 * a0 + (lag >= 1 ? a2 * a2 : 0.f); t1 = a1 * a1 + (lag >= 1 ? a3 * a3 : 0.f); }
            t0 = block_sum(t0, red); t1 = block_sum(t1, red);
            const float m0 = rsqrtf(t0 + EPSF), m1 = rsqrtf(t1 + EPSF);
            const bf16_t* uc = UT + (size_t)c * NROW + NROWL;
            for (int idx = tid; idx < 4096; idx += NTHR) { const int b = idx >> 8, t = idx & 255; Zc[idx] = hy_sconv(uc + b * 256, t, 256, v0, v1, v2); }
            __syncthreads();
            const bf16_t* u1c = UT + (size_t)(256 + c) * NROW + NROWL; const bf16_t* u2c = UT + (size_t)(512 + c) * NROW + NROWL;
            for (int idx = tid; idx < 4096; idx += NTHR) { const int b = idx >> 8, t = idx & 255; float y = 0.f;
                for (int s = 0; s < 256; ++s) { const int d = t - s; const float h = d >= 0 ? HTc[d] : HTc[512 - d]; y += h * Zc[b * 256 + s]; }
                y = y * m0 + bias0 * Zc[idx];
                Z1c[idx] = hy_sconv(u1c + b * 256, t, 256, g0, g1, g2) * y; }
            __syncthreads();
            for (int idx = tid; idx < 4096; idx += NTHR) { const int b = idx >> 8, t = idx & 255; float y = 0.f;
                for (int s = 0; s < 256; ++s) { const int d = t - s; const float h = d >= 0 ? HTc[256 + d] : HTc[768 - d]; y += h * Z1c[b * 256 + s]; }
                y = y * m1 + bias1 * Z1c[idx];
                YT[(size_t)c * NROW + NROWL + idx] = f2bf(hy_sconv(u2c + b * 256, t, 256, e0, e1, e2) * y); }
            __syncthreads();
        }
    }
}

__device__ __forceinline__ void phase_hy_transpose(const Params& p, unsigned char* smem) {
    unsigned char* ws = launder_ws(p.ws);
    const bf16_t* YT = (const bf16_t*)(ws + WS_YT); bf16_t* Y = (bf16_t*)(ws + WS_U);
    bf16_t* tile = (bf16_t*)smem;
    const int tid = my_tid();
    const int ntile = 4 * (NROW / 64);
    for (int it = blockIdx.x; it < ntile; it += gridDim.x) {
        const int ct = it & 3, rt = it >> 2;
        __syncthreads();
        { const int ch = tid >> 3, seg = tid & 7;
          const u32x4 v = *(const u32x4*)(YT + (size_t)(ct * 64 + ch) * NROW + rt * 64 + seg * 8);
          unsigned* d = (unsigned*)(tile + ch * 66 + seg * 8); d[0] = v.x; d[1] = v.y; d[2] = v.z; d[3] = v.w; }
        __syncthreads();
        { const int r = tid >> 3, seg = tid & 7;
          unsigned wv[4];
#pragma unroll
          for (int k = 0; k < 4; ++k) wv[k] = (unsigned)tile[(seg * 8 + 2 * k) * 66 + r] | ((unsigned)tile[(seg * 8 + 2 * k + 1) * 66 + r] << 16);
          u32x4 o; o.x = wv[0]; o.y = wv[1]; o.z = wv[2]; o.w = wv[3];
          *(u32x4*)(Y + (size_t)(rt * 64 + r) * DM + 256 + ct * 64 + seg * 8) = o; }
    }
    __syncthreads();
}
#define ML_ITEMS 4352
__device__ __forceinline__ void ml_decode(int it, int& b, int& head, int& tc, int& tok0, int& jf, int& jb) {
    b = it / 272; const int r = it - b * 272; head = r / 68; tc = r - head * 68;
    tok0 = tc < 4 ? NROWL + b * TCX + 64 * tc : b * TL + 64 * (tc - 4);
    jf = tc; jb = tc < 4 ? 3 - tc : 71 - tc;
}

__device__ __forceinline__ void phase_ml_local(const Params& p, int l, unsigned char* smem) {
    unsigned char* ws = launder_ws(p.ws);
    const int tid = my_tid(), lane = tid & 63, w = tid >> 6;
    bf16_t* Kt = (bf16_t*)smem;
    bf16_t* VwF = Kt + 64 * 72;
    bf16_t* VwB = VwF + 64 * 72;
    float* Vs = (float*)(VwB + 64 * 72);
    float* vec = Vs + 64 * 65;
    float* igf = vec, *igb = vec + 64, *lff = vec + 128, *lfb = vec + 192, *wf = vec + 256, *wb = vec + 320, *scal = vec + 384;
    const bf16_t* P = (const bf16_t*)(ws + WS_P);
    const float* GT = (const float*)(ws + WS_GATES);
    float* MLA = (float*)(ws + WS_MLA); float* MLS = (float*)(ws + WS_MLS);
    const float* bg = p.in[I_BGATE] + l * 16;
    for (int it = blockIdx.x; it < ML_ITEMS; it += gridDim.x) {
        int b, head, tc, tok0, jf, jb; ml_decode(it, b, head, tc, tok0, jf, jb);
        __syncthreads();
        { const int s = tid >> 3, ch = tid & 7;
          const bf16_t* pr = P + (size_t)(tok0 + s) * PW + head * 64 + ch * 8;
          const u32x4 kv = *(const u32x4*)(pr + 768), vv = *(const u32x4*)(pr + 1024);
          const unsigned kw[4] = {kv.x, kv.y, kv.z, kv.w}, vw[4] = {vv.x, vv.y, vv.z, vv.w};
#pragma unroll
          for (int i = 0; i < 4; ++i) { Kt[(ch * 8 + 2 * i) * 72 + s] = f2bf(bflo(kw[i]) * 0.125f); Kt[(ch * 8 + 2 * i + 1) * 72 + s] = f2bf(bfhi(kw[i]) * 0.125f);
              Vs[s * 65 + ch * 8 + 2 * i] = bflo(vw[i]); Vs[s * 65 + ch * 8 + 2 * i + 1] = bfhi(vw[i]); } }
        if (tid < 64) { const float* g = GT + (size_t)(tok0 + tid) * 16;
            igf[tid] = g[head] + bg[head]; igb[tid] = g[4 + head] + bg[4 + head]; lff[tid] = log_sigmoid(g[8 + head] + bg[8 + head]); lfb[tid] = log_sigmoid(g[12 + head] + bg[12 + head]); }
        __syncthreads();
        if (tid < 128) {
            const int dirw = tid >> 6, tau = tid & 63, s = dirw ? 63 - tau : tau;
            const float lf = dirw ? lfb[s] : lff[s], ig = dirw ? igb[s] : igf[s];
            float cum = lf;
#pragma unroll
            for (int o = 1; o < 64; o <<= 1) { const float n = __shfl_up(cum, o); if (tau >= o) cum += n; }
            const float B = __shfl(cum, 63);
            const float ge = B - cum + ig;
            const float ml = wave_max(ge);
            (dirw ? wb : wf)[s] = expf(ge - ml);
            if (tau == 0) { scal[2 * dirw] = B; scal[2 * dirw + 1] = ml; } }
        __syncthreads();
        { const int e = tid >> 3, sc = (tid & 7) * 8; u32x4 a, c2; float x[8], y[8];
#pragma unroll
          for (int i = 0; i < 8; ++i) { const float v = Vs[(sc + i) * 65 + e]; x[i] = v * wf[sc + i]; y[i] = v * wb[sc + i]; }
          a.x = pack_bf16(x[0], x[1]); a.y = pack_bf16(x[2], x[3]); a.z = pack_bf16(x[4], x[5]); a.w = pack_bf16(x[6], x[7]);
          c2.x = pack_bf16(y[0], y[1]); c2.y = pack_bf16(y[2], y[3]); c2.z = pack_bf16(y[4], y[5]); c2.w = pack_bf16(y[6], y[7]);
          *(u32x4*)(VwF + e * 72 + sc) = a; *(u32x4*)(VwB + e * 72 + sc) = c2; }
        __syncthreads();
        const int dir = w >> 2, wl = w & 3, te = wl >> 1, tk = wl & 1;
        const int seq = (b * 4 + head) * 2 + dir, j = dir ? jb : jf;
        float* dst = MLA + ((size_t)seq * 68 + j) * 4160;
        { f32x16 C;
#pragma unroll
          for (int r = 0; r < 16; ++r) C[r] = 0.f;
          C = mma32((dir ? VwB : VwF) + 32 * te * 72, 72, Kt + 32 * tk * 72, 72, 64, C, lane);
#pragma unroll
          for (int r = 0; r < 16; ++r) dst[(32 * te + CROW(r, lane)) * 64 + 32 * tk + (lane & 31)] = C[r]; }
        if (wl == 0) {
            const float* wv = dir ? wb : wf; float s = 0.f;
            for (int t = 0; t < 64; ++t) s += wv[t] * bf2f(Kt[lane * 72 + t]);
            dst[4096 + lane] = s;
            if (lane == 0) { MLS[((size_t)seq * 68 + j) * 4 + 0] = scal[2 * dir]; MLS[((size_t)seq * 68 + j) * 4 + 1] = scal[2 * dir + 1]; }
        }
    }
    __syncthreads();
}

__device__ __forceinline__ void phase_ml_scan(const Params& p) {
    unsigned char* ws = launder_ws(p.ws);
    const int tid = my_tid();
    float* MLA = (float*)(ws + WS_MLA); float* MLS = (float*)(ws + WS_MLS);
    for (int it = blockIdx.x; it < 512; it += gridDim.x) {
        const int seq = it >> 2, part = it & 3;
        float* base = MLA + (size_t)seq * 68 * 4160 + part * 1040 + tid;
        float* sc = MLS + (size_t)seq * 68 * 4;
        const bool has2 = tid < 16;
        float m = 0.f, c0 = 0.f, c1 = 0.f, c2 = 0.f;
        for (int j0 = 0; j0 < 68; j0 += 4) {
            float a0[4], a1[4], a2[4], B[4], ML[4];
#pragma unroll
            for (int u = 0; u < 4; ++u) { float* q = base + (size_t)(j0 + u) * 4160; a0[u] = q[0]; a1[u] = q[512]; a2[u] = has2 ? q[1024] : 0.f; B[u] = sc[(j0 + u) * 4]; ML[u] = sc[(j0 + u) * 4 + 1]; }
#pragma unroll
            for (int u = 0; u < 4; ++u) { float* q = base + (size_t)(j0 + u) * 4160;
                const float mn = fmaxf(B[u] + m, ML[u]); const float wp = expf(B[u] + m - mn), wa = expf(ML[u] - mn);
                if (part == 0 && tid == 0) sc[(j0 + u) * 4 + 2] = m;
                q[0] = c0; q[512] = c1; if (has2) q[1024] = c2;
                c0 = wp * c0 + wa * a0[u]; c1 = wp * c1 + wa * a1[u]; c2 = wp * c2 + wa * a2[u]; m = mn; }
        }
    }
}

__device__ __forceinline__ void phase_ml_out(const Params& p, int l, unsigned char* smem) {
    unsigned char* ws = launder_ws(p.ws);
    const int tid = my_tid(), lane = tid & 63, w = tid >> 6;
    const int DSZ = 71680;
    const bf16_t* P = (const bf16_t*)(ws + WS_P);
    const float* GT = (const float*)(ws + WS_GATES);
    const float* MLA = (const float*)(ws + WS_MLA); const float* MLS = (const float*)(ws + WS_MLS);
    bf16_t* Y = (bf16_t*)(ws + WS_U);
    const float* bg = p.in[I_BGATE] + l * 16; const float* mln = p.in[I_MLNORM] + l * 64;
    for (int it = blockIdx.x; it < ML_ITEMS; it += gridDim.x) {
        int b, head, tc, tok0, jf, jb; ml_decode(it, b, head, tc, tok0, jf, jb);
        __syncthreads();
        {   const int s = tid >> 3, ch = tid & 7;
            const bf16_t* pr = P + (size_t)(tok0 + s) * PW + head * 64 + ch * 8;
            const u32x4 qv = *(const u32x4*)(pr + 512), kv = *(const u32x4*)(pr + 768), vv = *(const u32x4*)(pr + 1024);
            u32x4 ks; ks.x = pack_bf16(bflo(kv.x) * 0.125f, bfhi(kv.x) * 0.125f); ks.y = pack_bf16(bflo(kv.y) * 0.125f, bfhi(kv.y) * 0.125f);
            ks.z = pack_bf16(bflo(kv.z) * 0.125f, bfhi(kv.z) * 0.125f); ks.w = pack_bf16(bflo(kv.w) * 0.125f, bfhi(kv.w) * 0.125f);
            const unsigned vw[4] = {vv.x, vv.y, vv.z, vv.w};
#pragma unroll
            for (int d = 0; d < 2; ++d) { unsigned char* D = smem + d * DSZ; const int tau = d ? 63 - s : s;
                bf16_t* Qd = (bf16_t*)D; bf16_t* Kd = Qd + 64 * 72; bf16_t* Bd = Kd + 64 * 72 + 64 * 136;
                *(u32x4*)(Qd + tau * 72 + ch * 8) = qv; *(u32x4*)(Kd + tau * 72 + ch * 8) = ks;
#pragma unroll
                for (int i = 0; i < 4; ++i) { Bd[(ch * 8 + 2 * i) * 136 + tau] = (bf16_t)(vw[i] & 0xffff); Bd[(ch * 8 + 2 * i + 1) * 136 + tau] = (bf16_t)(vw[i] >> 16); } }
#pragma unroll
            for (int d = 0; d < 2; ++d) { unsigned char* D = smem + d * DSZ; bf16_t* Bd = (bf16_t*)D + 2 * 64 * 72 + 64 * 136;
                const int seq = (b * 4 + head) * 2 + d, j = d ? jb : jf;
                const float* st = MLA + ((size_t)seq * 68 + j) * 4160;
                const int e = tid >> 3, k0 = (tid & 7) * 8;
                const float4 c0 = *(const float4*)(st + e * 64 + k0), c1 = *(const float4*)(st + e * 64 + k0 + 4);
                u32x4 cw; cw.x = pack_bf16(c0.x, c0.y); cw.y = pack_bf16(c0.z, c0.w); cw.z = pack_bf16(c1.x, c1.y); cw.w = pack_bf16(c1.z, c1.w);
                *(u32x4*)(Bd + e * 136 + 64 + k0) = cw; }
            if (tid < 128) { const int d = tid >> 6, tau = tid & 63, tk = d ? 63 - tau : tau;
                float* vecs = (float*)(smem + d * DSZ + 53248);
                const int seq = (b * 4 + head) * 2 + d, j = d ? jb : jf;
                vecs[3 * 64 + tau] = MLA[((size_t)seq * 68 + j) * 4160 + 4096 + tau];
                const float* g = GT + (size_t)(tok0 + tk) * 16;
                vecs[4 * 64 + tau] = g[4 * d + head] + bg[4 * d + head];
                vecs[5 * 64 + tau] = log_sigmoid(g[8 + 4 * d + head] + bg[8 + 4 * d + head]); }
        }
        __syncthreads();
        if (tid < 128) { const int d = tid >> 6, tau = tid & 63; float* vecs = (float*)(smem + d * DSZ + 53248);
            const int seq = (b * 4 + head) * 2 + d, j = d ? jb : jf;
            const float m = MLS[((size_t)seq * 68 + j) * 4 + 2];
            float cum = vecs[5 * 64 + tau];
#pragma unroll
            for (int o = 1; o < 64; o <<= 1) { const float n = __shfl_up(cum, o); if (tau >= o) cum += n; }
            float mm = vecs[4 * 64 + tau] - cum;
#pragma unroll
            for (int o = 1; o < 64; o <<= 1) { const float n = __shfl_up(mm, o); if (tau >= o) mm = fmaxf(mm, n); }
            const float mt = cum + fmaxf(m, mm);
            vecs[tau] = cum; vecs[64 + tau] = mt; vecs[128 + tau] = expf(cum + m - mt); }
        __syncthreads();
        const int d = w >> 2, wl = w & 3, tt = wl >> 1, tx = wl & 1;
        unsigned char* D = smem + d * DSZ;
        bf16_t* Qd = (bf16_t*)D; bf16_t* Kd = Qd + 64 * 72; bf16_t* Ad = Kd + 64 * 72; bf16_t* Bd = Ad + 64 * 136;
        float* vecs = (float*)(D + 53248); float* Hd = vecs + 7 * 64;
        {   f32x16 S;
#pragma unroll
            for (int r = 0; r < 16; ++r) S[r] = 0.f;
            S = mma32(Qd + 32 * tt * 72, 72, Kd + 32 * tx * 72, 72, 64, S, lane);
            const int s = 32 * tx + (lane & 31); const float bs = vecs[s], igs = vecs[4 * 64 + s];
#pragma unroll
            for (int r = 0; r < 16; ++r) { const int t = 32 * tt + CROW(r, lane);
                const float val = (s <= t) ? S[r] * expf(vecs[t] - bs + igs - vecs[64 + t]) : 0.f;
                Ad[t * 136 + s] = f2bf(val); }
            const int tl = tid & 255, t = tl >> 2, qd = tl & 3; const float wi = vecs[128 + t];
#pragma unroll
            for (int i = 0; i < 16; ++i) Ad[t * 136 + 64 + 16 * qd + i] = f2bf(bf2f(Qd[t * 72 + 16 * qd + i]) * wi);
        }
        __syncthreads();
        {   f32x16 N;
#pragma unroll
            for (int r = 0; r < 16; ++r) N[r] = 0.f;
            N = mma32(Ad + 32 * tt * 136, 136, Bd + 32 * tx * 136, 136, 128, N, lane);
#pragma unroll
            for (int r = 0; r < 16; ++r) Hd[(32 * tt + CROW(r, lane)) * 65 + 32 * tx + (lane & 31)] = N[r];
            const int tl = tid & 255;
            if (tl < 64) { float dn = 0.f; for (int s = 0; s < 64; ++s) dn += bf2f(Ad[tl * 136 + s]) + bf2f(Ad[tl * 136 + 64 + s]) * vecs[3 * 64 + s]; vecs[6 * 64 + tl] = dn; }
        }
        __syncthreads();
        {   const int s = tid >> 3, e0 = (tid & 7) * 8;
            const float* vF = (const float*)(smem + 53248); const float* HF = vF + 7 * 64;
            const float* vB = (const float*)(smem + DSZ + 53248); const float* HB = vB + 7 * 64;
            const int tb = 63 - s;
            const float rf = 1.0f / fmaxf(fabsf(vF[6 * 64 + s]), expf(-vF[64 + s])), rb = 1.0f / fmaxf(fabsf(vB[6 * 64 + tb]), expf(-vB[64 + tb]));
            float y[8], ss = 0.f;
#pragma unroll
            for (int i = 0; i < 8; ++i) { y[i] = HF[s * 65 + e0 + i] * rf + HB[tb * 65 + e0 + i] * rb; ss += y[i] * y[i]; }
            ss += __shfl_xor(ss, 1); ss += __shfl_xor(ss, 2); ss += __shfl_xor(ss, 4);
            const float rinv = rsqrtf(ss * (1.0f / 64.0f) + EPSF);
            const u32x4 ov = *(const u32x4*)(P + (size_t)(tok0 + s) * PW + 1280 + head * 64 + e0);
            const float op[8] = {bflo(ov.x), bfhi(ov.x), bflo(ov.y), bfhi(ov.y), bflo(ov.z), bfhi(ov.z), bflo(ov.w), bfhi(ov.w)};
            float o[8];
#pragma unroll
            for (int i = 0; i < 8; ++i) o[i] = y[i] * rinv * mln[e0 + i] / (1.0f + expf(-op[i]));
            u32x4 wv; wv.x = pack_bf16(o[0], o[1]); wv.y = pack_bf16(o[2], o[3]); wv.z = pack_bf16(o[4], o[5]); wv.w = pack_bf16(o[6], o[7]);
            *(u32x4*)(Y + (size_t)(tok0 + s) * DM + 512 + head * 64 + e0) = wv;
        }
    }
    __syncthreads();
}
#ifndef DUPMASK
#define DUPMASK 0
#endif
#define REP(k) for (int _rep = 0; _rep < 1 + ((DUPMASK >> (k)) & 1); ++_rep)
extern __shared__ __attribute__((aligned(16))) unsigned char smem_raw[];

__global__ void __launch_bounds__(NTHR, 2) trunk_fwd(Params p) {
    unsigned char* smem = smem_raw;
    volatile LAS unsigned* xbw = (volatile LAS unsigned*)(smem_raw + LDS_BYTES - 16);
    if (threadIdx.x == 0) { xbw[0] = 0u; xbw[1] = 0u; xbw[2] = 0u; xbw[3] = 0u; }
    __syncthreads();
    XcdBarrier bar = xcd_barrier_post((unsigned*)(p.ws + WS_BAR), xbw);
    unsigned char* ws = p.ws;
    LAS unsigned char* lds = (LAS unsigned char*)smem_raw;
    const int G = gridDim.x, c = blockIdx.x;
    for (int l = 0; l < DEPTH; ++l) {
        REP(5) phase_W(p, l, smem);
        xcd_barrier(bar);
        REP(6) phase_norm<1>(p, l, smem);
        xcd_barrier(bar);
        REP(10) {   pg8::Gemm g; g.A = (const bf16_t*)(ws + WS_U); g.Bt = (const bf16_t*)(ws + WS_U); g.M = 0; g.N = 0; g.K = DM;
            InProjOrder S{G, c}; EpiInProj E{(bf16_t*)(ws + WS_P), (bf16_t*)(ws + WS_UT)};
            pg8::gemm_phase(lds, g, S, E); }
        xcd_barrier(bar);
        phase_prep(p, l, smem);
        xcd_barrier(bar);
        REP(0) phase_hyena(p, l, smem);
        REP(1) phase_attnD(p, l, smem);
        REP(2) phase_attnA(p, l, smem);
        REP(3) phase_ml_local(p, l, smem);
        xcd_barrier(bar);
        phase_ml_scan(p);
        REP(9) phase_hy_transpose(p, smem);
        xcd_barrier(bar);
        REP(4) phase_ml_out(p, l, smem);
        xcd_barrier(bar);
        {   pg8::Gemm g; g.A = (const bf16_t*)(ws + WS_U); g.Bt = (const bf16_t*)(ws + WS_WOUT); g.M = 0; g.N = 0; g.K = DM;
            OutProjOrder S{G, c};
            EpiOut E{l == 0 ? p.in[I_X] : p.out, l == 0 ? p.in[I_CTX] : (const float*)(ws + WS_CTX), p.out, (float*)(ws + WS_CTX), (const float*)(ws + WS_MOD)};
            pg8::gemm_phase(lds, g, S, E); }
        xcd_barrier(bar);
        phase_norm<2>(p, l, smem);
        xcd_barrier(bar);
        REP(7) phase_topk(p, smem);
        xcd_barrier(bar);
        REP(8) phase_gather(p);
        xcd_barrier(bar);
        REP(11) {   pg8::Gemm g; g.A = (const bf16_t*)(ws + WS_XE); g.Bt = (const bf16_t*)(ws + WS_WGU); g.M = 0; g.N = 0; g.K = DM;
            GateUpOrder S{G, c}; EpiGU E{(bf16_t*)(ws + WS_HID)};
            pg8::gemm_phase(lds, g, S, E); }
        xcd_barrier(bar);
        REP(12) {   pg8::Gemm g; g.A = (const bf16_t*)(ws + WS_HID); g.Bt = (const bf16_t*)(ws + WS_WD); g.M = 0; g.N = 0; g.K = DM;
            DownOrder S{G, c}; EpiDown E{(bf16_t*)(ws + WS_XE), (const float*)(ws + WS_SGATE)};
            pg8::gemm_phase(lds, g, S, E); }
        xcd_barrier(bar);
        phase_combine(p);
        xcd_barrier(bar);
    }
}

extern "C" void kernel_launch(void* const* d_in, const int* in_sizes, int n_in, void* d_out, int out_size, void* d_ws, size_t ws_size, hipStream_t stream) {
    static int grid = 0;
    if (grid == 0) {
        if (n_in != 34 || out_size != NROWL * DM || ws_size < WS_END) { fprintf(stderr, "kernel_launch: unexpected shapes (n_in %d out %d ws %zu need %zu)\n", n_in, out_size, ws_size, (size_t)WS_END); grid = -1; return; }
        int dev = 0, cus = 0;
        if (hipGetDevice(&dev) != hipSuccess || hipDeviceGetAttribute(&cus, hipDeviceAttributeMultiprocessorCount, dev) != hipSuccess) { grid = -1; return; }
        if (hipFuncSetAttribute((const void*)trunk_fwd, hipFuncAttributeMaxDynamicSharedMemorySize, LDS_BYTES) != hipSuccess) { fprintf(stderr, "kernel_launch: hipFuncSetAttribute failed\n"); grid = -1; return; }
        int per_cu = 0;
        if (hipOccupancyMaxActiveBlocksPerMultiprocessor(&per_cu, (const void*)trunk_fwd, NTHR, LDS_BYTES) != hipSuccess || per_cu < 1) { fprintf(stderr, "kernel_launch: occupancy query says %d\n", per_cu); }
        (void)hipGetLastError();
        grid = cus;
        if (grid > 256) grid = 256;
        grid &= ~7;
    }
    if (grid <= 0) return;
    (void)hipMemsetAsync((char*)d_ws + WS_BAR, 0, 16384, stream);
    Params p{};
    for (int i = 0; i < 34; ++i) p.in[i] = (const float*)d_in[i];
    p.out = (float*)d_out; p.ws = (unsigned char*)d_ws;
    hipLaunchKernelGGL(trunk_fwd, dim3(grid), dim3(NTHR), LDS_BYTES, stream, p);
}
```

Before: 16.16 ms.

## Fuse expert gather into gate-up GEMM and overlap next-layer weight prep with combine

The gate-up expert GEMM now reads token rows straight from the normalized activations through a slot-to-row index, so the separate gather phase and its barrier go away. Next-layer weight conversion and adaLN/Hyena precompute are split out and run inside the current layer's down-projection and combine phases. The modulation buffer is double-buffered so this overlap is safe, and combine is apparently fused with the next layer's norm. Other changes: kernarg pointers are read through a pinned scalar path, and the norm phase prefetches the next row into registers. Together these cut global barriers and memory traffic per layer, at the cost of more complex scheduling and a new gathered-load GEMM path.

```diff
diff --git a/kernel.hip b/kernel.hip
--- a/kernel.hip
+++ b/kernel.hip
@@ -35,7 +35,8 @@
 constexpr size_t al256(size_t x) { return (x + 255) & ~size_t(255); }
 constexpr size_t WS_BAR   = 0;
 constexpr size_t WS_MOD   = al256(WS_BAR + 16384);
-constexpr size_t WS_HID2L = al256(WS_MOD + (size_t)17 * 6144 * 4);
+constexpr size_t MOD_BYTES = al256((size_t)17 * 6144 * 4);
+constexpr size_t WS_HID2L = al256(WS_MOD + 2 * MOD_BYTES);
 constexpr size_t WS_HID2C = al256(WS_HID2L + (size_t)4096 * 64 * 4);
 constexpr size_t WS_GATES = al256(WS_HID2C + (size_t)256 * 64 * 4);
 constexpr size_t WS_AFF   = al256(WS_GATES + (size_t)NROW * 16 * 4);
@@ -70,6 +71,11 @@
 __device__ __forceinline__ int my_tid() { int t = threadIdx.x; asm volatile("" : "+v"(t)); return t; }
 #define GAS __attribute__((address_space(1)))
 __device__ __forceinline__ unsigned char* launder_ws(unsigned char* q) { GAS unsigned char* g = (GAS unsigned char*)q; asm volatile("" : "+s"(g)); return (unsigned char*)g; }
+#define CAS __attribute__((address_space(4)))
+__device__ __forceinline__ const float* pin_ptr(int i) { const CAS char* ka = (const CAS char*)__builtin_amdgcn_kernarg_segment_ptr(); asm volatile("" : "+s"(ka));
+    const GAS float* g = *(const GAS float* const CAS*)(ka + 8 * i); return (const float*)g; }
+#define PIN(i) pin_ptr(i)
+#define POUT() ((float*)pin_ptr(34))
 __device__ __forceinline__ float bf2f(bf16_t v) { return __uint_as_float((unsigned)v << 16); }
 __device__ __forceinline__ bf16_t f2bf(float f) { unsigned u = __float_as_uint(f); u += 0x7fffu + ((u >> 16) & 1u); return (bf16_t)(u >> 16); }
 __device__ __forceinline__ unsigned pack_bf16(float lo, float hi) { return (unsigned)f2bf(lo) | ((unsigned)f2bf(hi) << 16); }
@@ -262,6 +268,111 @@
 #undef PG8_BAR
 #undef PG8_SCHED
 }
+template <class Epi, class Sched>
+__device__ __forceinline__ void gemm_phase_gather(LAS unsigned char* lds, const Gemm g, const Sched& S, const Epi& E, const int* __restrict__ srow) {
+    const int tid = my_tid(), wid = __builtin_amdgcn_readfirstlane(tid >> 6), lane = tid & 63, wr = wid >> 2, wc = wid & 3, fr = lane & 15, fq = lane >> 4;
+    const int K = g.K, nt = K / BK;
+    unsigned voffB[2];
+#pragma unroll
+    for (int i = 0; i < 2; ++i) { int R, C; stage_rc(tid * 16 + i * 8192, R, C); const int Rb = Epi::PERM ? ((R & ~31) + perm32(R & 31)) : R;
+        voffB[i] = (unsigned)(Rb * K + C) * 2u; }
+    unsigned gcur[2][2], gnxt[2][2];
+#define PG8_LOADG(dst, u) do { const int _t = my_tid(); _Pragma("unroll") for (int _i = 0; _i < 2; ++_i) { int _R, _C; stage_rc(_t * 16 + _i * 8192, _R, _C); _Pragma("unroll") for (int _h = 0; _h < 2; ++_h) \
+        dst[_h][_i] = (unsigned)srow[(u).pm * 256 + 128 * _h + _R] * (unsigned)(K * 2) + (unsigned)_C * 2u; } } while (0)
+#define PG8_STAGEG(bufoff, gofs, kbyte) do { _Pragma("unroll") for (int _i = 0; _i < 2; ++_i) \
+        __builtin_amdgcn_global_load_lds((const unsigned*)((const char*)g.A + (gofs)[_i] + (kbyte)), (LAS unsigned*)(lds + (bufoff) + ldsw + _i * 8192), 16, 0, 0); } while (0)
+    const size_t kstep = (size_t)(BK * 2);
+    const size_t hstep = (size_t)HALF * K * 2;
+    const size_t tstep = 2 * hstep;
+    const unsigned ldsw = (unsigned)wid * 1024u;
+    const int aoff = lds_byte(wr * 64 + fr, fq * 8), boff = lds_byte(wc * 32 + fr, fq * 8);
+#define PG8_SA(b, h) (((b) * 2 + (h)) * HTB)
+#define PG8_SB(b, h) ((4 + (b) * 2 + (h)) * HTB)
+#define PG8_STAGE(bufoff, gbase, voff) do { _Pragma("unroll") for (int _i = 0; _i < 2; ++_i) \
+        __builtin_amdgcn_global_load_lds((const unsigned*)((const char*)(gbase) + (voff)[_i]), (LAS unsigned*)(lds + (bufoff) + ldsw + _i * 8192), 16, 0, 0); } while (0)
+#define PG8_LDA(dst, b, h) do { _Pragma("unroll") for (int m = 0; m < 4; ++m) _Pragma("unroll") for (int k = 0; k < 2; ++k) dst[m][k] = *(const LAS bf16x8*)(lds + PG8_SA(b, h) + aoff + m * 2048 + k * 1024); } while (0)
+#define PG8_LDB(dst, b, h) do { _Pragma("unroll") for (int n = 0; n < 2; ++n) _Pragma("unroll") for (int k = 0; k < 2; ++k) dst[n][k] = *(const LAS bf16x8*)(lds + PG8_SB(b, h) + boff + n * 2048 + k * 1024); } while (0)
+#define PG8_MMA(ai, bj, At, Bt) do { __builtin_amdgcn_s_setprio(1); _Pragma("unroll") for (int m = 0; m < 4; ++m) _Pragma("unroll") for (int n = 0; n < 2; ++n) _Pragma("unroll") for (int k = 0; k < 2; ++k) \
+        acc[ai][bj][m][n] = __builtin_amdgcn_mfma_f32_16x16x32_bf16(Bt[n][k], At[m][k], acc[ai][bj][m][n], 0, 0, 0); __builtin_amdgcn_s_setprio(0); } while (0)
+#define PG8_WAIT_V(n) asm volatile("s_waitcnt vmcnt(" #n ")" ::: "memory")
+#define PG8_WAIT_L(n) asm volatile("s_waitcnt lgkmcnt(" #n ")" ::: "memory")
+#define PG8_BAR __builtin_amdgcn_s_barrier()
+#define PG8_SCHED __builtin_amdgcn_sched_barrier(0)
+    Unit cur, nxt; int ui = 0;
+    if (!S.next(0, cur)) return;
+    f32x4 acc[2][2][4][2];
+#pragma unroll
+    for (int a = 0; a < 2; ++a)
+#pragma unroll
+        for (int b = 0; b < 2; ++b)
+#pragma unroll
+            for (int m = 0; m < 4; ++m)
+#pragma unroll
+                for (int n = 0; n < 2; ++n) acc[a][b][m][n] = (f32x4){0.f, 0.f, 0.f, 0.f};
+    bf16x8 At[4][2], B0[2][2], B1[2][2];
+    const char* cB = (const char*)g.Bt + (size_t)cur.pn * tstep;
+    PG8_LOADG(gcur, cur);
+    PG8_STAGE(PG8_SB(0, 0), cB, voffB); PG8_STAGEG(PG8_SA(0, 0), gcur[0], 0); PG8_STAGE(PG8_SB(0, 1), cB + hstep, voffB); PG8_STAGEG(PG8_SA(0, 1), gcur[1], 0);
+    if (wr == 1) PG8_BAR;
+    PG8_WAIT_V(4); PG8_BAR;
+    PG8_STAGE(PG8_SB(1, 0), cB + kstep, voffB); PG8_STAGEG(PG8_SA(1, 0), gcur[0], kstep); PG8_STAGE(PG8_SB(1, 1), cB + hstep + kstep, voffB);
+    PG8_WAIT_V(6); PG8_BAR;
+    for (;;) {
+        const bool has_next = S.next(ui + 1, nxt);
+        const char* nB = has_next ? (const char*)g.Bt + (size_t)nxt.pn * tstep : cB;
+        if (has_next) PG8_LOADG(gnxt, nxt); else { gnxt[0][0] = gcur[0][0]; gnxt[0][1] = gcur[0][1]; gnxt[1][0] = gcur[1][0]; gnxt[1][1] = gcur[1][1]; }
+        for (int t = 0; t < nt; t += 2) {
+            const bool last = (t == nt - 2);
+            const size_t k1 = (size_t)(t + 1) * kstep, k2 = last ? 0 : (size_t)(t + 2) * kstep, k3 = k2 + kstep;
+            const char* b2 = last ? nB : cB + (size_t)(t + 2) * kstep; const char* b3 = b2 + kstep;
+            unsigned g0[2], g1[2];
+            g0[0] = last ? gnxt[0][0] : gcur[0][0]; g0[1] = last ? gnxt[0][1] : gcur[0][1]; g1[0] = last ? gnxt[1][0] : gcur[1][0]; g1[1] = last ? gnxt[1][1] : gcur[1][1];
+            PG8_LDB(B0, 0, 0); PG8_SCHED; PG8_LDA(At, 0, 0); PG8_STAGEG(PG8_SA(1, 1), gcur[1], k1);
+            PG8_WAIT_L(8); PG8_BAR; PG8_WAIT_L(0); PG8_MMA(0, 0, At, B0); PG8_BAR; PG8_SCHED;
+            PG8_LDB(B1, 0, 1); PG8_STAGE(PG8_SB(0, 0), b2, voffB);
+            PG8_BAR; PG8_WAIT_L(0); PG8_MMA(0, 1, At, B1); PG8_BAR;
+            PG8_LDA(At, 0, 1); PG8_STAGEG(PG8_SA(0, 0), g0, k2);
+            PG8_BAR; PG8_WAIT_L(0); PG8_MMA(1, 0, At, B0); PG8_BAR; PG8_SCHED;
+            PG8_STAGE(PG8_SB(0, 1), b2 + hstep, voffB);
+            PG8_WAIT_V(6); PG8_BAR; PG8_MMA(1, 1, At, B1); PG8_BAR;
+            PG8_LDB(B0, 1, 0); PG8_SCHED; PG8_LDA(At, 1, 0); PG8_STAGEG(PG8_SA(0, 1), g1, k2);
+            PG8_WAIT_L(8); PG8_BAR; PG8_WAIT_L(0); PG8_MMA(0, 0, At, B0); PG8_BAR; PG8_SCHED;
+            PG8_LDB(B1, 1, 1); PG8_STAGE(PG8_SB(1, 0), b3, voffB);
+            PG8_BAR; PG8_WAIT_L(0); PG8_MMA(0, 1, At, B1); PG8_BAR;
+            PG8_LDA(At, 1, 1); PG8_STAGEG(PG8_SA(1, 0), g0, k3);
+            PG8_BAR; PG8_WAIT_L(0); PG8_MMA(1, 0, At, B0); PG8_BAR; PG8_SCHED;
+            PG8_STAGE(PG8_SB(1, 1), b3 + hstep, voffB);
+            PG8_WAIT_V(6); PG8_BAR; PG8_MMA(1, 1, At, B1); PG8_BAR;
+        }
+        E(acc, cur, wr, wc, fr, fq);
+        if (!has_next) break;
+#pragma unroll
+        for (int a = 0; a < 2; ++a)
+#pragma unroll
+            for (int b = 0; b < 2; ++b)
+#pragma unroll
+                for (int m = 0; m < 4; ++m)
+#pragma unroll
+                    for (int n = 0; n < 2; ++n) acc[a][b][m][n] = (f32x4){0.f, 0.f, 0.f, 0.f};
+        cur = nxt; cB = nB; ++ui;
+        gcur[0][0] = gnxt[0][0]; gcur[0][1] = gnxt[0][1]; gcur[1][0] = gnxt[1][0]; gcur[1][1] = gnxt[1][1];
+    }
+    PG8_WAIT_V(0);
+    if (wr == 0) PG8_BAR;
+    PG8_BAR;
+#undef PG8_LOADG
+#undef PG8_STAGEG
+#undef PG8_SA
+#undef PG8_SB
+#undef PG8_STAGE
+#undef PG8_LDA
+#undef PG8_LDB
+#undef PG8_MMA
+#undef PG8_WAIT_V
+#undef PG8_WAIT_L
+#undef PG8_BAR
+#undef PG8_SCHED
+}
 }
 using pg8::Unit;
 struct InProjOrder { int G, c;
@@ -375,24 +486,26 @@
     __syncthreads();
 }
 
+template <int PART>
 __device__ __forceinline__ void phase_W(const Params& p, int l, unsigned char* smem) {
     unsigned char* ws = launder_ws(p.ws);
     const int tid = my_tid(), G = gridDim.x, bid = blockIdx.x;
-    { int4* inv4 = (int4*)(ws + WS_INV); const int n4 = NROW * 16 / 4;
+    if (PART == 0) { int4* inv4 = (int4*)(ws + WS_INV); const int n4 = NROW * 16 / 4;
       for (int i = bid * NTHR + tid; i < n4; i += G * NTHR) inv4[i] = make_int4(-1, -1, -1, -1); }
-    const float* w_in = p.in[I_WIN] + (size_t)l * DM * INW;
-    const float* w_out = p.in[I_WOUT] + (size_t)l * DM * DM;
-    const float* weg = p.in[I_WEG] + (size_t)l * NEXP * DM * DM;
-    const float* weu = p.in[I_WEU] + (size_t)l * NEXP * DM * DM;
-    const float* wed = p.in[I_WED] + (size_t)l * NEXP * DM * DM;
+    const float* w_in = PIN(I_WIN) + (size_t)l * DM * INW;
+    const float* w_out = PIN(I_WOUT) + (size_t)l * DM * DM;
+    const float* weg = PIN(I_WEG) + (size_t)l * NEXP * DM * DM;
+    const float* weu = PIN(I_WEU) + (size_t)l * NEXP * DM * DM;
+    const float* wed = PIN(I_WED) + (size_t)l * NEXP * DM * DM;
     bf16_t* WinT = (bf16_t*)(ws + WS_U) + (size_t)NROW * DM;
     bf16_t* WoutT = (bf16_t*)(ws + WS_WOUT);
     bf16_t* WguT = (bf16_t*)(ws + WS_WGU);
     bf16_t* WdT = (bf16_t*)(ws + WS_WD);
     const int N_IN = 768, N_OUT = 256, N_GU = 8192, N_D = 4096, N_ADA = 96, N_HID = 544;
-    const int total = N_IN + N_OUT + N_GU + N_D + N_ADA + N_HID;
+    const int NCVT = N_IN + N_OUT + N_GU + N_D;
+    const int total = (PART == 2) ? (N_ADA + N_HID) : (PART == 1 ? NCVT : NCVT + N_ADA + N_HID);
     for (int it = bid; it < total; it += G) {
-        int x = it;
+        int x = (PART == 2) ? it + NCVT : it;
         if (x < N_IN) { const int nt = x >> 4, kt = x & 15, n0 = nt * 64;
             int sc; if (n0 < 512) sc = n0; else if (n0 < 1536) sc = n0 + 768; else if (n0 < 2304) sc = n0 + 784; else sc = n0 - 1792;
             transpose_tile(smem, w_in, INW, sc, kt * 64, WinT, n0); continue; }
@@ -412,14 +525,14 @@
             const int n0 = x * 64;
             float* sv = (float*)smem;
             float* red = sv + 17 * 1024;
-            const float* c = p.in[I_C]; const float* cc = p.in[I_CCTX];
+            const float* c = PIN(I_C); const float* cc = PIN(I_CCTX);
             for (int idx = tid; idx < 17 * 1024; idx += NTHR) { const int r = idx >> 10, k = idx & 1023; const float v = r < 16 ? c[r * 1024 + k] : cc[k]; sv[idx] = v / (1.0f + expf(-v)); }
             __syncthreads();
             const int w = tid >> 6, lane = tid & 63;
             float acc[17];
 #pragma unroll
             for (int r = 0; r < 17; ++r) acc[r] = 0.f;
-            const float* wa = p.in[I_WADA] + (size_t)l * DM * 6144 + n0 + lane;
+            const float* wa = PIN(I_WADA) + (size_t)l * DM * 6144 + n0 + lane;
 #pragma unroll 2
             for (int k = 128 * w; k < 128 * w + 128; ++k) { const float wv = wa[(size_t)k * 6144];
 #pragma unroll
@@ -427,7 +540,7 @@
 #pragma unroll
             for (int r = 0; r < 17; ++r) red[(w * 17 + r) * 64 + lane] = acc[r];
             __syncthreads();
-            float* MOD = (float*)(ws + WS_MOD); const float* ba = p.in[I_BADA] + (size_t)l * 6144;
+            float* MOD = (float*)(ws + WS_MOD + (size_t)(l & 1) * MOD_BYTES); const float* ba = PIN(I_BADA) + (size_t)l * 6144;
             for (int idx = tid; idx < 17 * 64; idx += NTHR) { const int r = idx >> 6, j = idx & 63; float s = ba[n0 + j];
 #pragma unroll
                 for (int ww = 0; ww < 8; ++ww) s += red[(ww * 17 + r) * 64 + j];
@@ -446,8 +559,8 @@
                        v = (j <= 16) ? cosf(a) : -sinf(a); }
                 zf[li * 36 + j] = v; }
             __syncthreads();
-            const float* fw1 = p.in[I_FW1] + (size_t)l * 33 * 64; const float* fb1 = p.in[I_FB1] + l * 64; const float* fr = p.in[I_FREQ] + l * 64;
-            const float* fw2 = p.in[I_FW2] + (size_t)l * 64 * 64; const float* fb2 = p.in[I_FB2] + l * 64;
+            const float* fw1 = PIN(I_FW1) + (size_t)l * 33 * 64; const float* fb1 = PIN(I_FB1) + l * 64; const float* fr = PIN(I_FREQ) + l * 64;
+            const float* fw2 = PIN(I_FW2) + (size_t)l * 64 * 64; const float* fb2 = PIN(I_FB2) + l * 64;
             float a = fb1[j];
 #pragma unroll 3
             for (int i = 0; i < 33; ++i) a += zf[li * 36 + i] * fw1[i * 64 + j];
@@ -469,34 +582,45 @@
     const int tid = my_tid(), lane = tid & 63, wave = tid >> 6;
     float* Wg = (float*)smem;
     for (int idx = tid; idx < 16384; idx += NTHR) { const int k = idx >> 4, j = idx & 15;
-        Wg[j * 1024 + k] = (WHICH == 1) ? p.in[I_WIN][(size_t)l * DM * INW + (size_t)k * INW + 2304 + j] : p.in[I_WROUTER][(size_t)l * DM * 16 + k * 16 + j]; }
-    __syncthreads();
-    const float* gain = p.in[WHICH == 1 ? I_N1G : I_N2G] + (size_t)l * DM;
-    const float* MOD = (const float*)(ws + WS_MOD);
+        Wg[j * 1024 + k] = (WHICH == 1) ? PIN(I_WIN)[(size_t)l * DM * INW + (size_t)k * INW + 2304 + j] : PIN(I_WROUTER)[(size_t)l * DM * 16 + k * 16 + j]; }
+    __syncthreads();
+    const float* gain = PIN(WHICH == 1 ? I_N1G : I_N2G) + (size_t)l * DM;
+    const float* MOD = (const float*)(ws + WS_MOD + (size_t)(l & 1) * MOD_BYTES);
     bf16_t* U = (bf16_t*)(ws + WS_U);
     float* outv = (float*)(ws + (WHICH == 1 ? WS_GATES : WS_AFF));
-    const float* xl = (WHICH == 1 && l == 0) ? p.in[I_X] : p.out;
-    const float* xc = (WHICH == 1 && l == 0) ? p.in[I_CTX] : (const float*)(ws + WS_CTX);
-    for (int row = blockIdx.x * 8 + wave; row < NROW; row += gridDim.x * 8) {
-        const float* src = row < NROWL ? xl + (size_t)row * DM : xc + (size_t)(row - NROWL) * DM;
+    const float* xl = (WHICH == 1 && l == 0) ? PIN(I_X) : POUT();
+    const float* xc = (WHICH == 1 && l == 0) ? PIN(I_CTX) : (const float*)(ws + WS_CTX);
+    const int rstride = gridDim.x * 8;
+    float4 cur[4];
+    { const int row = blockIdx.x * 8 + wave; const float* src = row < NROWL ? xl + (size_t)row * DM : xc + (size_t)(row - NROWL) * DM;
+#pragma unroll
+      for (int i = 0; i < 4; ++i) cur[i] = *(const float4*)(src + 256 * i + 4 * lane); }
+    for (int row = blockIdx.x * 8 + wave; row < NROW; row += rstride) {
+        float4 nxt[4];
+        { const int r2 = row + rstride < NROW ? row + rstride : row; const float* s2 = r2 < NROWL ? xl + (size_t)r2 * DM : xc + (size_t)(r2 - NROWL) * DM;
+#pragma unroll
+          for (int i = 0; i < 4; ++i) nxt[i] = *(const float4*)(s2 + 256 * i + 4 * lane); }
         const float* mod = MOD + (size_t)(row < NROWL ? (row >> 12) : 16) * 6144 + (WHICH == 1 ? 0 : 3072);
         float ss = 0.f;
 #pragma unroll
-        for (int i = 0; i < 4; ++i) { const float4 v = *(const float4*)(src + 256 * i + 4 * lane); ss += v.x * v.x + v.y * v.y + v.z * v.z + v.w * v.w; }
+        for (int i = 0; i < 4; ++i) ss += cur[i].x * cur[i].x + cur[i].y * cur[i].y + cur[i].z * cur[i].z + cur[i].w * cur[i].w;
         ss = wave_sum(ss);
         const float inv = rsqrtf(ss * (1.0f / 1024.0f) + EPSF);
         float part[16];
 #pragma unroll
         for (int j = 0; j < 16; ++j) part[j] = 0.f;
-#pragma unroll 1
+#pragma unroll
         for (int i = 0; i < 4; ++i) { const int k = 256 * i + 4 * lane;
-            const float4 v = *(const float4*)(src + k);
+            const float4 v = cur[i];
             const float4 g = *(const float4*)(gain + k), sh = *(const float4*)(mod + k), sc = *(const float4*)(mod + 1024 + k);
             float4 h; h.x = v.x * inv * g.x * (1.f + sc.x) + sh.x; h.y = v.y * inv * g.y * (1.f + sc.y) + sh.y; h.z = v.z * inv * g.z * (1.f + sc.z) + sh.z; h.w = v.w * inv * g.w * (1.f + sc.w) + sh.w;
             u32x2 w; w.x = pack_bf16(h.x, h.y); w.y = pack_bf16(h.z, h.w);
             *(u32x2*)(U + (size_t)row * DM + k) = w;
 #pragma unroll
-            for (int j = 0; j < 16; ++j) { const float4 wv = *(const float4*)(Wg + j * 1024 + k); part[j] += h.x * wv.x + h.y * wv.y + h.z * wv.z + h.w * wv.w; } }
+            for (int j = 0; j < 16; ++j) { const float4 wv = *(const float4*)(Wg + j * 1024 + k); part[j] += h.x * wv.x + h.y * wv.y + h.z * wv.z + h.w * wv.w; }
+            asm volatile("" ::: "memory"); }
+#pragma unroll
+        for (int i = 0; i < 4; ++i) cur[i] = nxt[i];
         float v8[8], v4[4], v2[2], v1;
         { const bool up = (lane & 32) != 0;
 #pragma unroll
@@ -526,8 +650,8 @@
     for (int idx = tid; idx < 64 * 8; idx += NTHR) { const int pos = idx >> 3, f = idx & 7; const float inv = powf(10000.0f, -(float)f / 8.0f); float s, c; sincosf((float)pos * inv, &s, &c); ropeD[idx] = make_float2(c, s); }
     __syncthreads();
     bf16_t* P = (bf16_t*)(ws + WS_P);
-    const float* aqn = p.in[I_AQN] + l * 64; const float* akn = p.in[I_AKN] + l * 64;
-    const float* dqn = p.in[I_DQN] + l * 32; const float* dkn = p.in[I_DKN] + l * 32;
+    const float* aqn = PIN(I_AQN) + l * 64; const float* akn = PIN(I_AKN) + l * 64;
+    const float* dqn = PIN(I_DQN) + l * 32; const float* dkn = PIN(I_DKN) + l * 32;
     for (int row = blockIdx.x * 8 + wave; row < NROW; row += gridDim.x * 8) {
         const bool lat = row < NROWL; const int t = row & 4095; const int prow = t >> 6, pcol = t & 63;
         bf16_t* pr = P + (size_t)row * PW;
@@ -651,33 +775,88 @@
     }
 }
 
-__device__ __forceinline__ void phase_combine(const Params& p) {
+template <bool NEXT>
+__device__ __forceinline__ void phase_combine(const Params& p, int l, unsigned char* smem) {
     unsigned char* ws = launder_ws(p.ws);
-    const int lane = my_tid() & 63, wave = my_tid() >> 6;
-    const int* INV = (const int*)(ws + WS_INV);
+    const int tid = my_tid(), lane = tid & 63, wave = tid >> 6;
+    int* INV = (int*)(ws + WS_INV);
     const bf16_t* YS = (const bf16_t*)(ws + WS_XE);
-    const float* MOD = (const float*)(ws + WS_MOD);
-    for (int row = blockIdx.x * 8 + wave; row < NROW; row += gridDim.x * 8) {
-        const int myinv = INV[(size_t)row * 16 + (lane & 15)];
+    const float* MODc = (const float*)(ws + WS_MOD + (size_t)(l & 1) * MOD_BYTES);
+    const float* MODn = (const float*)(ws + WS_MOD + (size_t)((l + 1) & 1) * MOD_BYTES);
+    float* Wg = (float*)smem;
+    bf16_t* U = (bf16_t*)(ws + WS_U); float* GT = (float*)(ws + WS_GATES);
+    const float* gain = PIN(I_N1G) + (size_t)(NEXT ? l + 1 : 0) * DM;
+    if (NEXT) { for (int idx = tid; idx < 16384; idx += NTHR) { const int k = idx >> 4, j = idx & 15; Wg[j * 1024 + k] = PIN(I_WIN)[(size_t)(l + 1) * DM * INW + (size_t)k * INW + 2304 + j]; }
+        __syncthreads(); }
+    const int rstride = gridDim.x * 8;
+    float* ctxres = (float*)(ws + WS_CTX); float* outp = POUT();
+    int myinv; float4 xc4[4];
+    { const int row = blockIdx.x * 8 + wave; myinv = INV[(size_t)row * 16 + (lane & 15)];
+      const float* x = row < NROWL ? outp + (size_t)row * DM : ctxres + (size_t)(row - NROWL) * DM;
+#pragma unroll
+      for (int i = 0; i < 4; ++i) xc4[i] = *(const float4*)(x + 256 * i + 4 * lane); }
+    for (int row = blockIdx.x * 8 + wave; row < NROW; row += rstride) {
+        int ninv; float4 xn4[4];
+        { const int r2 = row + rstride < NROW ? row + rstride : row; ninv = INV[(size_t)r2 * 16 + (lane & 15)];
+          const float* x2 = r2 < NROWL ? outp + (size_t)r2 * DM : ctxres + (size_t)(r2 - NROWL) * DM;
+#pragma unroll
+          for (int i = 0; i < 4; ++i) xn4[i] = *(const float4*)(x2 + 256 * i + 4 * lane); }
         float acc[16];
 #pragma unroll
         for (int j = 0; j < 16; ++j) acc[j] = 0.f;
         for (int e = 0; e < 16; ++e) { const int s = __shfl(myinv, e);
             if (s >= 0) {
 #pragma unroll
-                for (int i = 0; i < 2; ++i) { const u32x4 w = *(const u32x4*)(YS + (size_t)s * DM + 512 * i + 8 * lane);
-                    acc[8 * i + 0] += bflo(w.x); acc[8 * i + 1] += bfhi(w.x); acc[8 * i + 2] += bflo(w.y); acc[8 * i + 3] += bfhi(w.y);
-                    acc[8 * i + 4] += bflo(w.z); acc[8 * i + 5] += bfhi(w.z); acc[8 * i + 6] += bflo(w.w); acc[8 * i + 7] += bfhi(w.w); } } }
-        float* x = row < NROWL ? p.out + (size_t)row * DM : (float*)(ws + WS_CTX) + (size_t)(row - NROWL) * DM;
-        const float* gt = MOD + (size_t)(row < NROWL ? (row >> 12) : 16) * 6144 + 5120;
-#pragma unroll
-        for (int i = 0; i < 2; ++i)
-#pragma unroll
-            for (int h = 0; h < 2; ++h) { const int k = 512 * i + 8 * lane + 4 * h;
-                float4 xv = *(float4*)(x + k); const float4 g = *(const float4*)(gt + k);
-                xv.x += g.x * acc[8 * i + 4 * h + 0]; xv.y += g.y * acc[8 * i + 4 * h + 1]; xv.z += g.z * acc[8 * i + 4 * h + 2]; xv.w += g.w * acc[8 * i + 4 * h + 3];
-                *(float4*)(x + k) = xv; }
-    }
+                for (int i = 0; i < 4; ++i) { const u32x2 w = *(const u32x2*)(YS + (size_t)s * DM + 256 * i + 4 * lane);
+                    acc[4 * i + 0] += bflo(w.x); acc[4 * i + 1] += bfhi(w.x); acc[4 * i + 2] += bflo(w.y); acc[4 * i + 3] += bfhi(w.y); } } }
+        if (lane < 16) INV[(size_t)row * 16 + lane] = -1;
+        float* x = row < NROWL ? outp + (size_t)row * DM : ctxres + (size_t)(row - NROWL) * DM;
+        const int mrow = row < NROWL ? (row >> 12) : 16;
+        const float* gt = MODc + (size_t)mrow * 6144 + 5120;
+        float ss = 0.f;
+#pragma unroll
+        for (int i = 0; i < 4; ++i) { const int k = 256 * i + 4 * lane;
+            float4 xv = xc4[i]; const float4 g = *(const float4*)(gt + k);
+            xv.x += g.x * acc[4 * i + 0]; xv.y += g.y * acc[4 * i + 1]; xv.z += g.z * acc[4 * i + 2]; xv.w += g.w * acc[4 * i + 3];
+            *(float4*)(x + k) = xv;
+            acc[4 * i + 0] = xv.x; acc[4 * i + 1] = xv.y; acc[4 * i + 2] = xv.z; acc[4 * i + 3] = xv.w;
+            ss += xv.x * xv.x + xv.y * xv.y + xv.z * xv.z + xv.w * xv.w; }
+        myinv = ninv;
+#pragma unroll
+        for (int i = 0; i < 4; ++i) xc4[i] = xn4[i];
+        if (NEXT) {
+            ss = wave_sum(ss);
+            const float inv = rsqrtf(ss * (1.0f / 1024.0f) + EPSF);
+            const float* mod = MODn + (size_t)mrow * 6144;
+            float part[16];
+#pragma unroll
+            for (int j = 0; j < 16; ++j) part[j] = 0.f;
+#pragma unroll
+            for (int i = 0; i < 4; ++i) { const int k = 256 * i + 4 * lane;
+                const float4 g = *(const float4*)(gain + k), sh = *(const float4*)(mod + k), sc = *(const float4*)(mod + 1024 + k);
+                float4 h; h.x = acc[4 * i + 0] * inv * g.x * (1.f + sc.x) + sh.x; h.y = acc[4 * i + 1] * inv * g.y * (1.f + sc.y) + sh.y; h.z = acc[4 * i + 2] * inv * g.z * (1.f + sc.z) + sh.z; h.w = acc[4 * i + 3] * inv * g.w * (1.f + sc.w) + sh.w;
+                u32x2 w; w.x = pack_bf16(h.x, h.y); w.y = pack_bf16(h.z, h.w);
+                *(u32x2*)(U + (size_t)row * DM + k) = w;
+#pragma unroll
+                for (int j = 0; j < 16; ++j) { const float4 wv = *(const float4*)(Wg + j * 1024 + k); part[j] += h.x * wv.x + h.y * wv.y + h.z * wv.z + h.w * wv.w; }
+                asm volatile("" ::: "memory"); }
+            float v8[8], v4[4], v2[2], v1;
+            { const bool up = (lane & 32) != 0;
+#pragma unroll
+              for (int j = 0; j < 8; ++j) { const float send = up ? part[j] : part[8 + j], keep = up ? part[8 + j] : part[j]; v8[j] = keep + __shfl_xor(send, 32); } }
+            { const bool up = (lane & 16) != 0;
+#pragma unroll
+              for (int j = 0; j < 4; ++j) { const float send = up ? v8[j] : v8[4 + j], keep = up ? v8[4 + j] : v8[j]; v4[j] = keep + __shfl_xor(send, 16); } }
+            { const bool up = (lane & 8) != 0;
+#pragma unroll
+              for (int j = 0; j < 2; ++j) { const float send = up ? v4[j] : v4[2 + j], keep = up ? v4[2 + j] : v4[j]; v2[j] = keep + __shfl_xor(send, 8); } }
+            { const bool up = (lane & 4) != 0; const float send = up ? v2[0] : v2[1], keep = up ? v2[1] : v2[0]; v1 = keep + __shfl_xor(send, 4); }
+            v1 += __shfl_xor(v1, 2); v1 += __shfl_xor(v1, 1);
+            const int jx = ((lane >> 5) & 1) * 8 + ((lane >> 4) & 1) * 4 + ((lane >> 3) & 1) * 2 + ((lane >> 2) & 1);
+            if ((lane & 3) == 0) GT[(size_t)row * 16 + jx] = v1;
+        }
+    }
+    __syncthreads();
 }
 struct AttnItem { int qrow0, qpos0, qcol, kcol, vcol, ycol; int nt0, krow0, kpos0, masked; int nt1, krow1; float M2, sink2, lam, postscale; const float* subgain; };
 #define FA_LD 72
@@ -794,7 +973,7 @@
 __device__ __forceinline__ void phase_attnA(const Params& p, int l, unsigned char* smem) {
     unsigned char* ws = launder_ws(p.ws);
     const bf16_t* P = (const bf16_t*)(ws + WS_P); bf16_t* Y = (bf16_t*)(ws + WS_U);
-    const float bound = 8.0f * LOG2E * 1.02f * max_abs_vec(p.in[I_AQN] + l * 64, 64) * max_abs_vec(p.in[I_AKN] + l * 64, 64);
+    const float bound = 8.0f * LOG2E * 1.02f * max_abs_vec(PIN(I_AQN) + l * 64, 64) * max_abs_vec(PIN(I_AKN) + l * 64, 64);
     for (int x = blockIdx.x; x < 1088; x += gridDim.x) {
         AttnItem it; it.subgain = nullptr; it.lam = 0.f; it.postscale = 1.f;
         int b, h, n;
@@ -805,20 +984,20 @@
             it.qrow0 = NROWL + b * TCX; it.qpos0 = 0; it.nt0 = 0; it.krow0 = 0; it.kpos0 = 0; it.masked = 0; }
         it.nt1 = 4; it.krow1 = NROWL + b * TCX;
         it.qcol = h * 64; it.kcol = 256 + (h >> 1) * 64; it.vcol = 384 + (h >> 1) * 64; it.ycol = h * 64;
-        it.sink2 = p.in[I_ASINK][l * 4 + h] * LOG2E; it.M2 = fmaxf(bound, it.sink2);
+        it.sink2 = PIN(I_ASINK)[l * 4 + h] * LOG2E; it.M2 = fmaxf(bound, it.sink2);
         fattn_item<1>(P, Y, it, smem);
     }
 }
 __device__ __forceinline__ void phase_attnD(const Params& p, int l, unsigned char* smem) {
     unsigned char* ws = launder_ws(p.ws);
     const bf16_t* P = (const bf16_t*)(ws + WS_P); bf16_t* Y = (bf16_t*)(ws + WS_U);
-    const float bound = 5.656854249f * LOG2E * 1.02f * max_abs_vec(p.in[I_DQN] + l * 32, 32) * max_abs_vec(p.in[I_DKN] + l * 32, 32);
+    const float bound = 5.656854249f * LOG2E * 1.02f * max_abs_vec(PIN(I_DQN) + l * 32, 32) * max_abs_vec(PIN(I_DKN) + l * 32, 32);
     float d1 = 0.f, d2 = 0.f;
-    for (int i = 0; i < 32; ++i) { d1 += p.in[I_LQ1][l * 32 + i] * p.in[I_LK1][l * 32 + i]; d2 += p.in[I_LQ2][l * 32 + i] * p.in[I_LK2][l * 32 + i]; }
+    for (int i = 0; i < 32; ++i) { d1 += PIN(I_LQ1)[l * 32 + i] * PIN(I_LK1)[l * 32 + i]; d2 += PIN(I_LQ2)[l * 32 + i] * PIN(I_LK2)[l * 32 + i]; }
     const float lam_init = 0.8f - 0.6f * expf(-0.3f * (float)l);
     const float lam = expf(d1) - expf(d2) + lam_init;
     for (int x = blockIdx.x; x < 1088; x += gridDim.x) {
-        AttnItem it; it.subgain = p.in[I_DSUB] + l * 64; it.lam = lam; it.postscale = 1.0f - lam_init; it.sink2 = 0.f; it.M2 = bound;
+        AttnItem it; it.subgain = PIN(I_DSUB) + l * 64; it.lam = lam; it.postscale = 1.0f - lam_init; it.sink2 = 0.f; it.M2 = bound;
         int b, h, n;
         if (x < 1024) { b = x >> 6; h = (x >> 4) & 3; n = x & 15;
             it.qrow0 = b * TL + 256 * n; it.qpos0 = 0; it.nt0 = 64; it.krow0 = b * TL; it.kpos0 = 0; it.masked = 0; }
@@ -887,13 +1066,13 @@
     const bf16_t* UT = (const bf16_t*)(ws + WS_UT);
     bf16_t* YT = (bf16_t*)(ws + WS_YT);
     const float* H2L = (const float*)(ws + WS_HID2L); const float* H2C = (const float*)(ws + WS_HID2C);
-    const float* fw3 = p.in[I_FW3] + (size_t)l * 64 * 1024;
-    const float* cw = p.in[I_HYCONV] + (size_t)l * 3 * 768;
+    const float* fw3 = PIN(I_FW3) + (size_t)l * 64 * 1024;
+    const float* cw = PIN(I_HYCONV) + (size_t)l * 3 * 768;
     const float da = logf(1e-2f) / 1.5f, db = logf(1e-2f) / 0.3f;
     for (int c = blockIdx.x; c < 256; c += gridDim.x) {
         bf16_t* FB = (bf16_t*)(ws + WS_FBUF) + (size_t)c * HY_FLEN;
         const float delta = fabsf(da + (float)c * ((db - da) / 255.0f));
-        const float bias0 = p.in[I_HYBIAS][l * 512 + c], bias1 = p.in[I_HYBIAS][l * 512 + 256 + c];
+        const float bias0 = PIN(I_HYBIAS)[l * 512 + c], bias1 = PIN(I_HYBIAS)[l * 512 + 256 + c];
         __syncthreads();
         if (tid < 256) fw3c[tid] = fw3[(size_t)(tid & 63) * 1024 + (tid >> 6) * 256 + c];
         __syncthreads();
@@ -1049,7 +1228,7 @@
     const bf16_t* P = (const bf16_t*)(ws + WS_P);
     const float* GT = (const float*)(ws + WS_GATES);
     float* MLA = (float*)(ws + WS_MLA); float* MLS = (float*)(ws + WS_MLS);
-    const float* bg = p.in[I_BGATE] + l * 16;
+    const float* bg = PIN(I_BGATE) + l * 16;
     for (int it = blockIdx.x; it < ML_ITEMS; it += gridDim.x) {
         int b, head, tc, tok0, jf, jb; ml_decode(it, b, head, tc, tok0, jf, jb);
         __syncthreads();
@@ -1133,7 +1312,7 @@
     const float* GT = (const float*)(ws + WS_GATES);
     const float* MLA = (const float*)(ws + WS_MLA); const float* MLS = (const float*)(ws + WS_MLS);
     bf16_t* Y = (bf16_t*)(ws + WS_U);
-    const float* bg = p.in[I_BGATE] + l * 16; const float* mln = p.in[I_MLNORM] + l * 64;
+    const float* bg = PIN(I_BGATE) + l * 16; const float* mln = PIN(I_MLNORM) + l * 64;
     for (int it = blockIdx.x; it < ML_ITEMS; it += gridDim.x) {
         int b, head, tc, tok0, jf, jb; ml_decode(it, b, head, tc, tok0, jf, jb);
         __syncthreads();
@@ -1230,6 +1409,7 @@
 #ifndef DUPMASK
 #define DUPMASK 0
 #endif
+#define XBAR() do { XcdBarrier _b; _b.bar = (unsigned*)(launder_ws(p.ws) + WS_BAR); _b.x = xb_xcc_id(); _b.st = xbw; xcd_barrier(_b); if ((DUPMASK >> 13) & 1) xcd_barrier(_b); } while (0)
 #define REP(k) for (int _rep = 0; _rep < 1 + ((DUPMASK >> (k)) & 1); ++_rep)
 extern __shared__ __attribute__((aligned(16))) unsigned char smem_raw[];
 
@@ -1238,52 +1418,51 @@
     volatile LAS unsigned* xbw = (volatile LAS unsigned*)(smem_raw + LDS_BYTES - 16);
     if (threadIdx.x == 0) { xbw[0] = 0u; xbw[1] = 0u; xbw[2] = 0u; xbw[3] = 0u; }
     __syncthreads();
-    XcdBarrier bar = xcd_barrier_post((unsigned*)(p.ws + WS_BAR), xbw);
+    (void)xcd_barrier_post((unsigned*)(p.ws + WS_BAR), xbw);
     unsigned char* ws = p.ws;
     LAS unsigned char* lds = (LAS unsigned char*)smem_raw;
     const int G = gridDim.x, c = blockIdx.x;
+    phase_W<0>(p, 0, smem);
+    XBAR();
+    phase_norm<1>(p, 0, smem);
+    XBAR();
     for (int l = 0; l < DEPTH; ++l) {
-        REP(5) phase_W(p, l, smem);
-        xcd_barrier(bar);
-        REP(6) phase_norm<1>(p, l, smem);
-        xcd_barrier(bar);
         REP(10) {   pg8::Gemm g; g.A = (const bf16_t*)(ws + WS_U); g.Bt = (const bf16_t*)(ws + WS_U); g.M = 0; g.N = 0; g.K = DM;
             InProjOrder S{G, c}; EpiInProj E{(bf16_t*)(ws + WS_P), (bf16_t*)(ws + WS_UT)};
             pg8::gemm_phase(lds, g, S, E); }
-        xcd_barrier(bar);
+        XBAR();
         phase_prep(p, l, smem);
-        xcd_barrier(bar);
+        XBAR();
         REP(0) phase_hyena(p, l, smem);
         REP(1) phase_attnD(p, l, smem);
         REP(2) phase_attnA(p, l, smem);
         REP(3) phase_ml_local(p, l, smem);
-        xcd_barrier(bar);
+        XBAR();
         phase_ml_scan(p);
         REP(9) phase_hy_transpose(p, smem);
-        xcd_barrier(bar);
+        XBAR();
         REP(4) phase_ml_out(p, l, smem);
-        xcd_barrier(bar);
+        XBAR();
         {   pg8::Gemm g; g.A = (const bf16_t*)(ws + WS_U); g.Bt = (const bf16_t*)(ws + WS_WOUT); g.M = 0; g.N = 0; g.K = DM;
             OutProjOrder S{G, c};
-            EpiOut E{l == 0 ? p.in[I_X] : p.out, l == 0 ? p.in[I_CTX] : (const float*)(ws + WS_CTX), p.out, (float*)(ws + WS_CTX), (const float*)(ws + WS_MOD)};
+            EpiOut E{l == 0 ? p.in[I_X] : p.out, l == 0 ? p.in[I_CTX] : (const float*)(ws + WS_CTX), p.out, (float*)(ws + WS_CTX), (const float*)(ws + WS_MOD + (size_t)(l & 1) * MOD_BYTES)};
             pg8::gemm_phase(lds, g, S, E); }
-        xcd_barrier(bar);
+        XBAR();
         phase_norm<2>(p, l, smem);
-        xcd_barrier(bar);
+        XBAR();
         REP(7) phase_topk(p, smem);
-        xcd_barrier(bar);
-        REP(8) phase_gather(p);
-        xcd_barrier(bar);
-        REP(11) {   pg8::Gemm g; g.A = (const bf16_t*)(ws + WS_XE); g.Bt = (const bf16_t*)(ws + WS_WGU); g.M = 0; g.N = 0; g.K = DM;
+        XBAR();
+        REP(11) {   pg8::Gemm g; g.A = (const bf16_t*)(ws + WS_U); g.Bt = (const bf16_t*)(ws + WS_WGU); g.M = 0; g.N = 0; g.K = DM;
             GateUpOrder S{G, c}; EpiGU E{(bf16_t*)(ws + WS_HID)};
-            pg8::gemm_phase(lds, g, S, E); }
-        xcd_barrier(bar);
+            pg8::gemm_phase_gather(lds, g, S, E, (const int*)(ws + WS_SROW)); }
+        XBAR();
         REP(12) {   pg8::Gemm g; g.A = (const bf16_t*)(ws + WS_HID); g.Bt = (const bf16_t*)(ws + WS_WD); g.M = 0; g.N = 0; g.K = DM;
             DownOrder S{G, c}; EpiDown E{(bf16_t*)(ws + WS_XE), (const float*)(ws + WS_SGATE)};
             pg8::gemm_phase(lds, g, S, E); }
-        xcd_barrier(bar);
-        phase_combine(p);
-        xcd_barrier(bar);
+        if (l + 1 < DEPTH) phase_W<2>(p, l + 1, smem);
+        XBAR();
+        if (l + 1 < DEPTH) { phase_combine<true>(p, l, smem); phase_W<1>(p, l + 1, smem); XBAR(); }
+        else phase_combine<false>(p, l, smem);
     }
 }
 
```

New measurement: 15.63 ms. -3.3%, faster.
